# Kernel tuning notes

Hardware: AMD Instinct MI355X
Metric: run time of the kernel (lower is better)

Reference implementation:

```python
"""One layer of a hybrid bidirectional encoder trunk, applied to two request groups with shared weights.

Layer = [adaLN-modulated pre-RMSNorm -> parallel token mixers (differential attention with T5 relative bias + QK-norm,
bidirectional chunked GLA) from ONE combined input projection -> per-branch projection to D_MODEL -> per-channel
sigmoid-gated merge -> ONE output projection -> adaLN gate + residual] then
[adaLN-modulated pre-RMSNorm -> squared-ReLU MLP -> adaLN gate + residual].

Inputs:  x_prompt (BATCH, SEQ, D_MODEL), x_sample (DEC_BATCH, DEC_SEQ, D_MODEL),
         c_prompt (BATCH, D_MODEL), c_sample (DEC_BATCH, D_MODEL), weights (per-layer weights stacked on a DEPTH axis).
Outputs: (y_prompt (BATCH, SEQ, D_MODEL), y_sample (DEC_BATCH, DEC_SEQ, D_MODEL)).
"""
import math
import jax, jax.numpy as jnp
from jax import lax
import numpy as np

D_MODEL = 1024
BATCH = 1
SEQ = 16384
DEPTH = 1
DEC_BATCH = 16
DEC_SEQ = 2048

HEAD_DIM_A = 64
V_DIM_A = 2 * HEAD_DIM_A
N_HEADS_A = D_MODEL // V_DIM_A
D_A = N_HEADS_A * V_DIM_A
QK_A = N_HEADS_A * 2 * HEAD_DIM_A
Q_BLOCK = 128
N_HEADS_B = 4
DK_B = D_MODEL // 2
DV_B = D_MODEL
KEY_DIM_B = DK_B // N_HEADS_B
V_DIM_B = DV_B // N_HEADS_B
GATE_RANK = 16
GATE_NORM = 16.0
CHUNK = 64
N_BUCKETS = 32
MAX_DISTANCE = 128
D_FF = 4 * D_MODEL
EPS = 1e-6

IN_SPLIT = [QK_A, QK_A, D_A, DK_B, DK_B, DV_B, DV_B, GATE_RANK, GATE_RANK, D_MODEL, D_MODEL]
IN_OFFSETS = [int(v) for v in np.cumsum(IN_SPLIT)[:-1]]
D_IN = int(sum(IN_SPLIT))


def rms_norm(x, g):
    xf = x.astype(jnp.float32)
    y = xf * lax.rsqrt(jnp.mean(xf * xf, axis=-1, keepdims=True) + EPS)
    return (y * g.astype(jnp.float32)).astype(x.dtype)


def t5_bucket(rel):
    """Bidirectional T5 bucket of rel = key_pos - query_pos (int32)."""
    nb = N_BUCKETS // 2
    max_exact = nb // 2
    ret = (rel > 0).astype(jnp.int32) * nb
    n = jnp.abs(rel)
    nf = jnp.maximum(n, 1).astype(jnp.float32)
    large = max_exact + (jnp.log(nf / max_exact) / math.log(MAX_DISTANCE / max_exact)
                         * (nb - max_exact)).astype(jnp.int32)
    large = jnp.minimum(large, nb - 1)
    return ret + jnp.where(n < max_exact, n, large)


def diff_attention(q, k, v, lam, rel_bias):
    """q, k: (B,S,H,2,dh) QK-normed; v: (B,S,H,dv); returns (B,S,H,dv).
    Full bidirectional attention, swept over 128-query blocks."""
    B, S = q.shape[0], q.shape[1]
    nblk = S // Q_BLOCK
    scale = HEAD_DIM_A ** -0.5
    qb = q.reshape(B, nblk, Q_BLOCK, N_HEADS_A, 2, HEAD_DIM_A).transpose(1, 0, 2, 3, 4, 5)
    kpos = jnp.arange(S, dtype=jnp.int32)
    vf = v.astype(jnp.float32)

    def one_block(args):
        q_blk, i = args
        qpos = i * Q_BLOCK + jnp.arange(Q_BLOCK, dtype=jnp.int32)
        bias = rel_bias[t5_bucket(kpos[None, :] - qpos[:, None])]
        bias = bias.transpose(2, 0, 1).astype(jnp.float32)
        s = jnp.einsum('bqhmd,bkhmd->bmhqk', q_blk, k).astype(jnp.float32) * scale + bias
        p = jax.nn.softmax(s, axis=-1)
        w = p[:, 0] - lam * p[:, 1]
        return jnp.einsum('bhqk,bkhd->bqhd', w, vf)

    o = lax.map(one_block, (qb, jnp.arange(nblk, dtype=jnp.int32)))
    return o.transpose(1, 0, 2, 3, 4).reshape(B, S, N_HEADS_A, V_DIM_A)


def gla_scan(q, k, v, g):
    """One-direction chunked GLA. q,k,g: (B,S,H,dk) float32 (g = log decay <= 0); v: (B,S,H,dv).
    Recurrence S_t = diag(exp g_t) S_{t-1} + k_t v_t^T, o_t = q_t S_t."""
    B, S, H, dk = q.shape
    dv = v.shape[-1]
    nc = S // CHUNK

    def to_chunks(t):
        return t.reshape(B, nc, CHUNK, H, t.shape[-1]).transpose(1, 0, 3, 2, 4)

    mask = jnp.tril(jnp.ones((CHUNK, CHUNK), dtype=bool))[:, :, None]

    def step(state, inp):
        qc, kc, vc, gc = inp
        b = jnp.cumsum(gc, axis=2)
        o_inter = jnp.einsum('bhcd,bhde->bhce', qc * jnp.exp(b), state)
        diff = b[:, :, :, None, :] - b[:, :, None, :, :]
        decay = jnp.where(mask, jnp.exp(jnp.minimum(diff, 0.0)), 0.0)
        a = jnp.einsum('bhid,bhjd,bhijd->bhij', qc, kc, decay)
        o = o_inter + jnp.einsum('bhij,bhje->bhie', a, vc)
        b_last = b[:, :, -1:, :]
        state = (jnp.exp(b_last[:, :, 0, :, None]) * state
                 + jnp.einsum('bhjd,bhje->bhde', kc * jnp.exp(b_last - b), vc))
        return state, o

    s0 = jnp.zeros((B, H, dk, dv), jnp.float32)
    _, o = lax.scan(step, s0, (to_chunks(q), to_chunks(k), to_chunks(v), to_chunks(g)))
    return o.transpose(1, 0, 3, 2, 4).reshape(B, S, H, dv)


def bidirectional_gla(q, k, v, g_fwd, g_bwd):
    o_f = gla_scan(q, k, v, g_fwd)
    flip = lambda t: jnp.flip(t, axis=1)
    o_b = flip(gla_scan(flip(q), flip(k), flip(v), flip(g_bwd)))
    return o_f + o_b


def encoder_layer(x, c, layer_idx, rel_bias, w_ada, b_ada, norm1_g, w_in, q_norm_g, k_norm_g,
                  lam_q1, lam_k1, lam_q2, lam_k2, subln_g, w_gate_f, b_gate_f, w_gate_b, b_gate_b,
                  gla_norm_g, w_branch_a, w_branch_b, w_out, norm2_g, w_up, w_down):
    B, S, _ = x.shape
    mod = jax.nn.silu(c) @ w_ada + b_ada
    shift1, scale1, gate1, shift2, scale2, gate2 = jnp.split(mod, 6, axis=-1)

    h = rms_norm(x, norm1_g) * (1.0 + scale1[:, None]) + shift1[:, None]
    proj = h @ w_in
    qa, ka, va, qg, kg, vg, og, lr_f, lr_b, ga, gb = jnp.split(proj, IN_OFFSETS, axis=-1)

    lambda_init = 0.8 - 0.6 * math.exp(-0.3 * layer_idx)
    lam = (jnp.exp(jnp.sum(lam_q1.astype(jnp.float32) * lam_k1.astype(jnp.float32)))
           - jnp.exp(jnp.sum(lam_q2.astype(jnp.float32) * lam_k2.astype(jnp.float32))) + lambda_init)
    qa = rms_norm(qa.reshape(B, S, N_HEADS_A, 2, HEAD_DIM_A), q_norm_g)
    ka = rms_norm(ka.reshape(B, S, N_HEADS_A, 2, HEAD_DIM_A), k_norm_g)
    oa = diff_attention(qa, ka, va.reshape(B, S, N_HEADS_A, V_DIM_A), lam, rel_bias)
    oa = (rms_norm(oa, subln_g) * (1.0 - lambda_init)).astype(x.dtype)
    ya = oa.reshape(B, S, D_A) @ w_branch_a

    f32 = jnp.float32
    g_f = jax.nn.log_sigmoid((lr_f @ w_gate_f + b_gate_f).astype(f32)) / GATE_NORM
    g_b = jax.nn.log_sigmoid((lr_b @ w_gate_b + b_gate_b).astype(f32)) / GATE_NORM
    hk = lambda t: t.reshape(B, S, N_HEADS_B, KEY_DIM_B)
    ob = bidirectional_gla(hk(qg.astype(f32)) * KEY_DIM_B ** -0.5, hk(kg.astype(f32)),
                           vg.astype(f32).reshape(B, S, N_HEADS_B, V_DIM_B), hk(g_f), hk(g_b))
    ob = rms_norm(ob, gla_norm_g) * jax.nn.silu(og.astype(f32)).reshape(B, S, N_HEADS_B, V_DIM_B)
    yb = ob.astype(x.dtype).reshape(B, S, DV_B) @ w_branch_b

    merged = jax.nn.sigmoid(ga) * ya + jax.nn.sigmoid(gb) * yb
    x = x + gate1[:, None] * (merged @ w_out)

    h2 = rms_norm(x, norm2_g) * (1.0 + scale2[:, None]) + shift2[:, None]
    u = jax.nn.relu(h2 @ w_up)
    x = x + gate2[:, None] * ((u * u) @ w_down)
    return x


def setup_inputs(seed: int = 0) -> dict:
    key = jax.random.key(seed)
    ks = jax.random.split(key, 32)
    nrm = lambda k, shape, s: jax.random.normal(k, shape, jnp.float32) * s
    L = DEPTH
    return {
        "x_prompt": nrm(ks[0], (BATCH, SEQ, D_MODEL), 1.0),
        "x_sample": nrm(ks[1], (DEC_BATCH, DEC_SEQ, D_MODEL), 1.0),
        "c_prompt": nrm(ks[2], (BATCH, D_MODEL), 1.0),
        "c_sample": nrm(ks[3], (DEC_BATCH, D_MODEL), 1.0),
        "rel_bias": nrm(ks[4], (N_BUCKETS, N_HEADS_A), 0.5),
        "w_ada": nrm(ks[5], (L, D_MODEL, 6 * D_MODEL), 0.2 * D_MODEL ** -0.5),
        "b_ada": nrm(ks[6], (L, 6 * D_MODEL), 0.02),
        "norm1_g": 1.0 + nrm(ks[7], (L, D_MODEL), 0.02),
        "w_in": nrm(ks[8], (L, D_MODEL, D_IN), D_MODEL ** -0.5),
        "q_norm_g": 1.0 + nrm(ks[9], (L, HEAD_DIM_A), 0.02),
        "k_norm_g": 1.0 + nrm(ks[10], (L, HEAD_DIM_A), 0.02),
        "lam_q1": nrm(ks[11], (L, HEAD_DIM_A), 0.1),
        "lam_k1": nrm(ks[12], (L, HEAD_DIM_A), 0.1),
        "lam_q2": nrm(ks[13], (L, HEAD_DIM_A), 0.1),
        "lam_k2": nrm(ks[14], (L, HEAD_DIM_A), 0.1),
        "subln_g": 1.0 + nrm(ks[15], (L, V_DIM_A), 0.02),
        "w_gate_f": nrm(ks[16], (L, GATE_RANK, DK_B), GATE_RANK ** -0.5),
        "b_gate_f": nrm(ks[17], (L, DK_B), 0.1),
        "w_gate_b": nrm(ks[18], (L, GATE_RANK, DK_B), GATE_RANK ** -0.5),
        "b_gate_b": nrm(ks[19], (L, DK_B), 0.1),
        "gla_norm_g": 1.0 + nrm(ks[20], (L, V_DIM_B), 0.02),
        "w_branch_a": nrm(ks[21], (L, D_A, D_MODEL), D_A ** -0.5),
        "w_branch_b": nrm(ks[22], (L, DV_B, D_MODEL), DV_B ** -0.5),
        "w_out": nrm(ks[23], (L, D_MODEL, D_MODEL), D_MODEL ** -0.5),
        "norm2_g": 1.0 + nrm(ks[24], (L, D_MODEL), 0.02),
        "w_up": nrm(ks[25], (L, D_MODEL, D_FF), D_MODEL ** -0.5),
        "w_down": nrm(ks[26], (L, D_FF, D_MODEL), D_FF ** -0.5),
    }


def reference(x_prompt, x_sample, c_prompt, c_sample, rel_bias, w_ada, b_ada, norm1_g, w_in,
              q_norm_g, k_norm_g, lam_q1, lam_k1, lam_q2, lam_k2, subln_g, w_gate_f, b_gate_f,
              w_gate_b, b_gate_b, gla_norm_g, w_branch_a, w_branch_b, w_out, norm2_g, w_up, w_down):
    def run_trunk(x, c):
        for l in range(DEPTH):
            x = encoder_layer(x, c, l, rel_bias, w_ada[l], b_ada[l], norm1_g[l], w_in[l],
                              q_norm_g[l], k_norm_g[l], lam_q1[l], lam_k1[l], lam_q2[l], lam_k2[l],
                              subln_g[l], w_gate_f[l], b_gate_f[l], w_gate_b[l], b_gate_b[l],
                              gla_norm_g[l], w_branch_a[l], w_branch_b[l], w_out[l], norm2_g[l],
                              w_up[l], w_down[l])
        return x

    y_prompt = run_trunk(x_prompt, c_prompt)
    y_sample = run_trunk(x_sample, c_sample)
    return (y_prompt, y_sample)
```

## Files before the change

kernel.hip:

```cpp
#include <hip/hip_runtime.h>
#include <hip/hip_cooperative_groups.h>
#include <cstdint>
#include <cstdio>
namespace cg = cooperative_groups;

#ifndef ONE_LAUNCH
#define ONE_LAUNCH 0
#endif

#define DI __device__ __forceinline__
typedef unsigned short bf16_t;
typedef short bf16x8 __attribute__((ext_vector_type(8)));
typedef float f32x16 __attribute__((ext_vector_type(16)));
typedef float f32x4 __attribute__((ext_vector_type(4)));
typedef float f32x2 __attribute__((ext_vector_type(2)));
typedef unsigned u32x4 __attribute__((ext_vector_type(4)));
typedef unsigned u32x2 __attribute__((ext_vector_type(2)));
typedef __bf16 bf16v2 __attribute__((ext_vector_type(2)));
#define OPAQUE(x) asm volatile("" : "+v"(x))
#define MFMA32(a, b, c) __builtin_amdgcn_mfma_f32_32x32x16_bf16((a), (b), (c), 0, 0, 0)

constexpr int TOKG = 16384;
constexpr int NPROJ = 6144;
constexpr float EPSN = 1e-6f;
constexpr float LOG2E = 1.4426950408889634f;
constexpr float QSCALE = 0.125f * LOG2E;

constexpr size_t MiB = 1024 * 1024;
constexpr size_t OFF_WIN = 0;
constexpr size_t OFF_WA = OFF_WIN + (size_t)8320 * 1024 * 2;
constexpr size_t OFF_WB = OFF_WA + 2 * MiB;
constexpr size_t OFF_WO = OFF_WB + 2 * MiB;
constexpr size_t OFF_WUP = OFF_WO + 2 * MiB;
constexpr size_t OFF_WDN = OFF_WUP + 8 * MiB;
constexpr size_t OFF_MOD = OFF_WDN + 8 * MiB;
constexpr size_t OFF_MISC = OFF_MOD + 512 * 1024;
constexpr size_t OFF_H = OFF_MISC + 4096;
constexpr size_t OFF_PROJ = OFF_H + 32 * MiB;
constexpr size_t OFF_VAT = OFF_PROJ + 192 * MiB;
constexpr size_t OFF_VGT = OFF_VAT + 32 * MiB;
constexpr size_t OFF_LR = OFF_VGT + 32 * MiB;
constexpr size_t OFF_GQ = OFF_LR + 2 * MiB;
constexpr size_t OFF_GK = OFF_GQ + 32 * MiB;
constexpr size_t OFF_GKT = OFF_GK + 32 * MiB;
constexpr size_t OFF_GE = OFF_GKT + 32 * MiB;
constexpr size_t OFF_OA = OFF_GE + 1 * MiB;
constexpr size_t WS_TOTAL = OFF_OA + 32 * MiB;

struct Params {
  const float *x_prompt, *x_sample, *c_prompt, *c_sample, *rel_bias, *w_ada, *b_ada, *norm1_g, *w_in, *q_norm_g, *k_norm_g,
      *lam_q1, *lam_k1, *lam_q2, *lam_k2, *subln_g, *w_gate_f, *b_gate_f, *w_gate_b, *b_gate_b, *gla_norm_g, *w_branch_a,
      *w_branch_b, *w_out, *norm2_g, *w_up, *w_down;
  float* out;
  char* ws;
};

DI float bf2f(bf16_t v) { return __uint_as_float(((unsigned)v) << 16); }
DI unsigned pk_bf16(float lo, float hi) { f32x2 v = {lo, hi}; bf16v2 b = __builtin_convertvector(v, bf16v2); return __builtin_bit_cast(unsigned, b); }
DI bf16_t f2bf(float x) { return (bf16_t)(pk_bf16(x, 0.f) & 0xffffu); }
DI int crow(int r, int h) { return (r & 3) + 8 * (r >> 2) + 4 * h; }
DI float sigmoidf_(float x) { return 1.f / (1.f + __expf(-x)); }
DI int permpos(int t) { return (t & ~12) | ((t & 4) << 1) | ((t & 8) >> 1); }
DI float half_sum32(float v) {
  v += __shfl_xor(v, 1); v += __shfl_xor(v, 2); v += __shfl_xor(v, 4); v += __shfl_xor(v, 8); v += __shfl_xor(v, 16); return v;
}
DI void zero_acc(f32x16 (&acc)[2][2]) {
#pragma unroll
  for (int a = 0; a < 2; ++a)
#pragma unroll
    for (int b = 0; b < 2; ++b)
#pragma unroll
      for (int r = 0; r < 16; ++r) acc[a][b][r] = 0.f;
}

struct GroupInfo { int S, nseq, b0; const float* x; float* out; };
DI GroupInfo group_info(const Params& p, int g) {
  GroupInfo gi;
  if (g == 0) { gi.S = 16384; gi.nseq = 1; gi.b0 = 0; gi.x = p.x_prompt; }
  else { gi.S = 2048; gi.nseq = 8; gi.b0 = 1 + (g - 1) * 8; gi.x = p.x_sample + (size_t)(g - 1) * TOKG * 1024; }
  gi.out = p.out + (size_t)g * TOKG * 1024;
  return gi;
}
DI int row_batch(const GroupInfo& gi, int row) { return gi.b0 + (gi.nseq == 1 ? 0 : (row >> 11)); }

template <bool SWAP>
DI void gemm_tile(const bf16_t* __restrict__ A, int lda, const bf16_t* __restrict__ Bt, int ldb, int K, f32x16 (&acc)[2][2], bf16_t* As, bf16_t* Bs) {
  const int tid = threadIdx.x, lane = tid & 63, wave = tid >> 6, wm = wave >> 1, wn = wave & 1;
  const int lr = tid >> 3, lc = (tid & 7) * 8;
  const bf16_t* ga = A + (size_t)lr * lda + lc;
  const bf16_t* gb = Bt + (size_t)lr * ldb + lc;
  u32x4 ra[4], rb[4];
#pragma unroll
  for (int i = 0; i < 4; ++i) { ra[i] = *(const u32x4*)(ga + (size_t)(32 * i) * lda); rb[i] = *(const u32x4*)(gb + (size_t)(32 * i) * ldb); }
  const int fr = lane & 31, fk = (lane >> 5) * 8;
  const bf16_t* pa = As + (wm * 64 + fr) * 72 + fk;
  const bf16_t* pb = Bs + (wn * 64 + fr) * 72 + fk;
  for (int k0 = 0; k0 < K; k0 += 64) {
    __syncthreads();
#pragma unroll
    for (int i = 0; i < 4; ++i) { *(u32x4*)(As + (lr + 32 * i) * 72 + lc) = ra[i]; *(u32x4*)(Bs + (lr + 32 * i) * 72 + lc) = rb[i]; }
    __syncthreads();
    if (k0 + 64 < K) {
#pragma unroll
      for (int i = 0; i < 4; ++i) { ra[i] = *(const u32x4*)(ga + (size_t)(32 * i) * lda + k0 + 64); rb[i] = *(const u32x4*)(gb + (size_t)(32 * i) * ldb + k0 + 64); }
    }
#pragma unroll
    for (int s = 0; s < 4; ++s) {
      const bf16x8 a0 = *(const bf16x8*)(pa + s * 16), a1 = *(const bf16x8*)(pa + 32 * 72 + s * 16);
      const bf16x8 b0 = *(const bf16x8*)(pb + s * 16), b1 = *(const bf16x8*)(pb + 32 * 72 + s * 16);
      if (SWAP) {
        acc[0][0] = MFMA32(b0, a0, acc[0][0]); acc[0][1] = MFMA32(b1, a0, acc[0][1]);
        acc[1][0] = MFMA32(b0, a1, acc[1][0]); acc[1][1] = MFMA32(b1, a1, acc[1][1]);
      } else {
        acc[0][0] = MFMA32(a0, b0, acc[0][0]); acc[0][1] = MFMA32(a0, b1, acc[0][1]);
        acc[1][0] = MFMA32(a1, b0, acc[1][0]); acc[1][1] = MFMA32(a1, b1, acc[1][1]);
      }
    }
  }
}

struct TileSched {
  int j, step, total, NT, xcd, simple;
  DI TileSched(int bid, int nb, int NT_) {
    NT = NT_;
    if ((nb & 7) == 0) { xcd = bid & 7; j = bid >> 3; step = nb >> 3; total = 16 * NT; simple = 0; }
    else { xcd = 0; j = bid; step = nb; total = 128 * NT; simple = 1; }
  }
  DI bool next(int& mt, int& nt) {
    if (j >= total) return false;
    if (simple) { mt = j & 127; nt = j >> 7; }
    else { const int half = j / (8 * NT), jj = j - half * 8 * NT; mt = xcd * 16 + half * 8 + (jj & 7); nt = jj >> 3; }
    j += step; return true;
  }
};

DI int win_src_col(int n) { return n < 6144 ? n : (n < 8192 ? n + 32 : (n < 8224 ? n - 2048 : -1)); }

DI void transpose_tile(const float* __restrict__ W, int ldw, bf16_t* __restrict__ Wt, int K, int kt, int nt, bool is_win, float* sm) {
  const int tid = threadIdx.x, c = tid & 63, r0 = tid >> 6;
  const int n = nt * 64 + c; const int src = is_win ? win_src_col(n) : n;
  __syncthreads();
#pragma unroll
  for (int i = 0; i < 16; ++i) { const int k = r0 + 4 * i; sm[k * 65 + c] = (src >= 0) ? W[(size_t)(kt * 64 + k) * ldw + src] : 0.f; }
  __syncthreads();
#pragma unroll
  for (int i = 0; i < 16; ++i) { const int nn = r0 + 4 * i; Wt[(size_t)(nt * 64 + nn) * K + kt * 64 + c] = f2bf(sm[c * 65 + nn]); }
}

DI void mod_item(const Params& p, int cgi, char* smem) {
  float* tab = (float*)smem;
  float* red = tab + 17 * 512;
  float* mod = (float*)(p.ws + OFF_MOD);
  const int tid = threadIdx.x, cl = tid & 63, kq = tid >> 6, col = cgi * 64 + cl;
  float acc[17];
#pragma unroll
  for (int b = 0; b < 17; ++b) acc[b] = 0.f;
  for (int pass = 0; pass < 2; ++pass) {
    __syncthreads();
    for (int i = tid; i < 17 * 512; i += 256) {
      const int b = i >> 9, k = pass * 512 + (i & 511);
      const float cv = (b == 0) ? p.c_prompt[k] : p.c_sample[(b - 1) * 1024 + k];
      tab[i] = cv / (1.f + __expf(-cv));
    }
    __syncthreads();
    for (int kk = 0; kk < 128; ++kk) {
      const int k = kq * 128 + kk;
      const float w = p.w_ada[(size_t)(pass * 512 + k) * 6144 + col];
#pragma unroll
      for (int b = 0; b < 17; ++b) acc[b] += tab[b * 512 + k] * w;
    }
  }
  __syncthreads();
#pragma unroll
  for (int b = 0; b < 17; ++b) red[(kq * 17 + b) * 64 + cl] = acc[b];
  __syncthreads();
  for (int i = tid; i < 17 * 64; i += 256) {
    const int b = i >> 6, c = i & 63;
    const float s = red[(0 * 17 + b) * 64 + c] + red[(1 * 17 + b) * 64 + c] + red[(2 * 17 + b) * 64 + c] + red[(3 * 17 + b) * 64 + c];
    mod[b * 6144 + cgi * 64 + c] = s + p.b_ada[cgi * 64 + c];
  }
}

DI void phase_prologue(const Params& p, char* smem, int bid, int nb) {
  constexpr int N0 = 96, N1 = N0 + 2080, N2 = N1 + 256, N3 = N2 + 256, N4 = N3 + 256, N5 = N4 + 1024, N6 = N5 + 1024;
  for (int it = bid; it < N6 + 1; it += nb) {
    if (it < N0) mod_item(p, it, smem);
    else if (it < N1) { const int t = it - N0; transpose_tile(p.w_in, 8224, (bf16_t*)(p.ws + OFF_WIN), 1024, t & 15, t >> 4, true, (float*)smem); }
    else if (it < N2) { const int t = it - N1; transpose_tile(p.w_branch_a, 1024, (bf16_t*)(p.ws + OFF_WA), 1024, t & 15, t >> 4, false, (float*)smem); }
    else if (it < N3) { const int t = it - N2; transpose_tile(p.w_branch_b, 1024, (bf16_t*)(p.ws + OFF_WB), 1024, t & 15, t >> 4, false, (float*)smem); }
    else if (it < N4) { const int t = it - N3; transpose_tile(p.w_out, 1024, (bf16_t*)(p.ws + OFF_WO), 1024, t & 15, t >> 4, false, (float*)smem); }
    else if (it < N5) { const int t = it - N4; transpose_tile(p.w_up, 4096, (bf16_t*)(p.ws + OFF_WUP), 1024, t & 15, t >> 4, false, (float*)smem); }
    else if (it < N6) { const int t = it - N5; transpose_tile(p.w_down, 1024, (bf16_t*)(p.ws + OFF_WDN), 4096, t & 63, t >> 6, false, (float*)smem); }
    else {
      int* ctr = (int*)(p.ws + OFF_MISC);
      if (threadIdx.x < 4) ctr[threadIdx.x] = 0;
      if (threadIdx.x >= 64 && threadIdx.x < 128) {
        const int l = threadIdx.x - 64;
        float a = p.lam_q1[l] * p.lam_k1[l], b = p.lam_q2[l] * p.lam_k2[l];
#pragma unroll
        for (int m = 32; m >= 1; m >>= 1) { a += __shfl_xor(a, m); b += __shfl_xor(b, m); }
        if (l == 0) *(float*)(p.ws + OFF_MISC + 64) = __expf(a) - __expf(b) + 0.2f;
      }
    }
  }
}

DI void phase_modnorm(const Params& p, int g, const float* xin, const float* gvec, int shift_off, int scale_off, int bid, int nb) {
  const GroupInfo gi = group_info(p, g);
  const float* mod = (const float*)(p.ws + OFF_MOD);
  bf16_t* hout = (bf16_t*)(p.ws + OFF_H);
  const int lane = threadIdx.x & 63, wave = threadIdx.x >> 6;
  for (int row = bid * 4 + wave; row < TOKG; row += nb * 4) {
    const int b = row_batch(gi, row);
    const float* xr = xin + (size_t)row * 1024;
    f32x4 v[4]; float ss = 0.f;
#pragma unroll
    for (int i = 0; i < 4; ++i) { v[i] = *(const f32x4*)(xr + i * 256 + lane * 4); ss += v[i][0] * v[i][0] + v[i][1] * v[i][1] + v[i][2] * v[i][2] + v[i][3] * v[i][3]; }
#pragma unroll
    for (int m = 32; m >= 1; m >>= 1) ss += __shfl_xor(ss, m);
    const float rs = rsqrtf(ss * (1.f / 1024.f) + EPSN);
#pragma unroll
    for (int i = 0; i < 4; ++i) {
      const int c = i * 256 + lane * 4;
      const f32x4 gv = *(const f32x4*)(gvec + c), sc = *(const f32x4*)(mod + b * 6144 + scale_off + c), sh = *(const f32x4*)(mod + b * 6144 + shift_off + c);
      f32x4 y;
#pragma unroll
      for (int e = 0; e < 4; ++e) y[e] = v[i][e] * rs * gv[e] * (1.f + sc[e]) + sh[e];
      u32x2 o; o.x = pk_bf16(y[0], y[1]); o.y = pk_bf16(y[2], y[3]);
      *(u32x2*)(hout + (size_t)row * 1024 + c) = o;
    }
  }
}

DI void phase_gemm1(const Params& p, int g, char* smem, int bid, int nb) {
  bf16_t* As = (bf16_t*)smem; bf16_t* Bs = As + 128 * 72;
  const bf16_t* H = (const bf16_t*)(p.ws + OFF_H); const bf16_t* W = (const bf16_t*)(p.ws + OFF_WIN);
  bf16_t* proj = (bf16_t*)(p.ws + OFF_PROJ); bf16_t* vaT = (bf16_t*)(p.ws + OFF_VAT); bf16_t* vgT = (bf16_t*)(p.ws + OFF_VGT);
  float* lrb = (float*)(p.ws + OFF_LR);
  const int lane = threadIdx.x & 63, wave = threadIdx.x >> 6, wm_ = wave >> 1, wn_ = wave & 1, h_ = lane >> 5, l31_ = lane & 31;
  TileSched ts(bid, nb, 65);
  int mt, nt;
  while (ts.next(mt, nt)) {
    f32x16 acc[2][2]; zero_acc(acc);
    const bool swp = (nt >= 16 && nt < 24) || (nt >= 32 && nt < 40);
    const bf16_t* A = H + (size_t)mt * 128 * 1024; const bf16_t* B = W + (size_t)nt * 128 * 1024;
    if (swp) gemm_tile<true>(A, 1024, B, 1024, 1024, acc, As, Bs); else gemm_tile<false>(A, 1024, B, 1024, 1024, acc, As, Bs);
    int wm = wm_, wn = wn_, h = h_, l31 = l31_; OPAQUE(wm); OPAQUE(wn); OPAQUE(h); OPAQUE(l31);
    const int row0 = mt * 128;
    bf16_t* projt = proj + (size_t)row0 * NPROJ;
    if (nt < 16) {
      const float* gn = (nt < 8) ? p.q_norm_g : p.k_norm_g; const float sc = (nt < 8) ? QSCALE : 1.f;
      const float g0 = gn[l31] * sc, g1 = gn[32 + l31] * sc;
#pragma unroll
      for (int mi = 0; mi < 2; ++mi)
#pragma unroll
        for (int r = 0; r < 16; ++r) {
          const float a0 = acc[mi][0][r], a1 = acc[mi][1][r];
          const float ss = half_sum32(a0 * a0 + a1 * a1);
          const float rs = rsqrtf(ss * (1.f / 64.f) + EPSN);
          bf16_t* dst = projt + (wm * 64 + mi * 32 + crow(r, h)) * NPROJ + nt * 128 + wn * 64 + l31;
          dst[0] = f2bf(a0 * rs * g0); dst[32] = f2bf(a1 * rs * g1);
        }
    } else if (nt < 24) {
#pragma unroll
      for (int mi = 0; mi < 2; ++mi) {
        const int pp = permpos(row0 + wm * 64 + mi * 32 + l31);
#pragma unroll
        for (int ni = 0; ni < 2; ++ni)
#pragma unroll
          for (int r = 0; r < 16; ++r) { const int n = (nt - 16) * 128 + wn * 64 + ni * 32 + crow(r, h); vaT[(size_t)n * TOKG + pp] = f2bf(acc[mi][ni][r]); }
      }
    } else if (nt < 40 && nt >= 32) {
#pragma unroll
      for (int mi = 0; mi < 2; ++mi) {
        const int tok = row0 + wm * 64 + mi * 32 + l31, chunk = tok >> 6, tk = tok & 63;
#pragma unroll
        for (int ni = 0; ni < 2; ++ni)
#pragma unroll
          for (int r = 0; r < 16; ++r) {
            const int n = (nt - 32) * 128 + wn * 64 + ni * 32 + crow(r, h); const int hd = n >> 8, dv = n & 255;
            vgT[((size_t)(hd * 256 + chunk) * 256 + dv) * 64 + tk] = f2bf(acc[mi][ni][r]);
          }
      }
    } else if (nt < 64) {
      const int coff = (nt < 32) ? nt * 128 - 1024 : nt * 128 - 2048;
      const int mode = (nt < 32) ? 0 : (nt < 48 ? 1 : 2);
#pragma unroll
      for (int mi = 0; mi < 2; ++mi)
#pragma unroll
        for (int ni = 0; ni < 2; ++ni)
#pragma unroll
          for (int r = 0; r < 16; ++r) {
            float v = acc[mi][ni][r];
            if (mode == 1) v = v * sigmoidf_(v); else if (mode == 2) v = sigmoidf_(v);
            projt[(wm * 64 + mi * 32 + crow(r, h)) * NPROJ + coff + wn * 64 + ni * 32 + l31] = f2bf(v);
          }
    } else {
      if (wn == 0) {
#pragma unroll
        for (int mi = 0; mi < 2; ++mi)
#pragma unroll
          for (int r = 0; r < 16; ++r) (lrb + (size_t)row0 * 32)[(wm * 64 + mi * 32 + crow(r, h)) * 32 + l31] = acc[mi][0][r];
      }
    }
  }
}

DI float logsig16(float z) { return (fminf(z, 0.f) - __logf(1.f + __expf(-fabsf(z)))) * (1.f / 16.f); }

DI void phase_gla_prep(const Params& p, int g, char* smem, int bid, int nb) {
  float* lrs = (float*)smem;
  float* tot = lrs + 1024;
  const bf16_t* proj = (const bf16_t*)(p.ws + OFF_PROJ); const float* lrb = (const float*)(p.ws + OFF_LR);
  bf16_t* gq = (bf16_t*)(p.ws + OFF_GQ); bf16_t* gk = (bf16_t*)(p.ws + OFF_GK); bf16_t* gkt = (bf16_t*)(p.ws + OFF_GKT); float* ge = (float*)(p.ws + OFF_GE);
  const int tid = threadIdx.x, d = tid & 127, half = tid >> 7;
  for (int item = bid; item < 2048; item += nb) {
    const int c = item & 255, head = (item >> 8) & 3, dir = item >> 10, dd = head * 128 + d;
    __syncthreads();
#pragma unroll
    for (int i = 0; i < 4; ++i) { const int idx = tid + 256 * i; lrs[idx] = lrb[(size_t)(c * 64 + (idx >> 4)) * 32 + dir * 16 + (idx & 15)]; }
    const float* wgp = dir ? p.w_gate_b : p.w_gate_f;
    float wg[16];
#pragma unroll
    for (int r = 0; r < 16; ++r) wg[r] = wgp[r * 512 + dd];
    const float bg = (dir ? p.b_gate_b : p.b_gate_f)[dd];
    __syncthreads();
    float tsum = 0.f;
    for (int tt = 0; tt < 32; ++tt) {
      const float* l = lrs + (half * 32 + tt) * 16; float z = bg;
#pragma unroll
      for (int r = 0; r < 16; ++r) z += l[r] * wg[r];
      tsum += logsig16(z);
    }
    tot[half * 128 + d] = tsum;
    __syncthreads();
    const float t0 = tot[d], t1 = tot[128 + d], TOTAL = t0 + t1;
    float run = half ? t0 : 0.f;
    const size_t blk = (size_t)((dir * 4 + head) * 256 + c);
    unsigned ktp[16];
#pragma unroll
    for (int tt = 0; tt < 32; ++tt) {
      const int t = half * 32 + tt;
      const float* l = lrs + t * 16; float z = bg;
#pragma unroll
      for (int r = 0; r < 16; ++r) z += l[r] * wg[r];
      const float gv = logsig16(z);
      const float b = dir ? (TOTAL - run) : (run + gv);
      run += gv;
      const size_t tg = (size_t)c * 64 + t;
      const float qv = bf2f(proj[tg * NPROJ + 2048 + dd]), kv = bf2f(proj[tg * NPROJ + 2560 + dd]);
      const float qt = qv * __expf(b) * 0.08838834764831845f, kt = kv * __expf(-b);
      gq[(blk * 64 + t) * 128 + d] = f2bf(qt);
      const bf16_t kb = f2bf(kt);
      gk[(blk * 64 + t) * 128 + d] = kb;
      if (tt & 1) ktp[tt >> 1] |= ((unsigned)kb) << 16; else ktp[tt >> 1] = kb;
    }
    bf16_t* kd = gkt + (blk * 128 + d) * 64 + half * 32;
#pragma unroll
    for (int q = 0; q < 4; ++q) { u32x4 v = {ktp[4 * q], ktp[4 * q + 1], ktp[4 * q + 2], ktp[4 * q + 3]}; *(u32x4*)(kd + 8 * q) = v; }
    if (half == 0) ge[blk * 128 + d] = __expf(TOTAL);
  }
}

DI void gla_scan_unit(const Params& p, int g, int u, char* smem) {
  const GroupInfo gi = group_info(p, g);
  bf16_t* St = (bf16_t*)smem;
  bf16_t* Am = St + 64 * 136;
  const int slice = u & 3, dir = (u >> 2) & 1, head = (u >> 3) & 3, seq = u >> 5;
  const int nchunk = gi.S >> 6, chunk0 = seq * nchunk;
  const int tid = threadIdx.x, lane = tid & 63, wave = tid >> 6, wi = wave >> 1, wd = wave & 1, h = lane >> 5, l31 = lane & 31;
  const bf16_t* gq = (const bf16_t*)(p.ws + OFF_GQ); const bf16_t* gk = (const bf16_t*)(p.ws + OFF_GK); const bf16_t* gkt = (const bf16_t*)(p.ws + OFF_GKT);
  const float* ge = (const float*)(p.ws + OFF_GE); const bf16_t* vgT = (const bf16_t*)(p.ws + OFF_VGT);
  bf16_t* od = (bf16_t*)gi.out + (size_t)dir * TOKG * 1024;
  __syncthreads();
  for (int i = tid; i < 64 * 136 / 2; i += 256) ((unsigned*)St)[i] = 0u;
  f32x16 Sacc[2];
#pragma unroll
  for (int t = 0; t < 2; ++t)
#pragma unroll
    for (int r = 0; r < 16; ++r) Sacc[t][r] = 0.f;
  __syncthreads();
  for (int step = 0; step < nchunk; ++step) {
    const int cgk = chunk0 + (dir ? nchunk - 1 - step : step);
    const size_t blk = (size_t)((dir * 4 + head) * 256 + cgk);
    const bf16_t* gq_c = gq + blk * 8192; const bf16_t* gk_c = gk + blk * 8192; const bf16_t* gkt_c = gkt + blk * 8192;
    const bf16_t* vt_c = vgT + ((size_t)(head * 256 + cgk) * 256 + slice * 64) * 64;
    const float* e_c = ge + blk * 128;
    bf16x8 qf[8], kf[8], vf[4];
#pragma unroll
    for (int s = 0; s < 8; ++s) { qf[s] = *(const bf16x8*)(gq_c + (wi * 32 + l31) * 128 + s * 16 + h * 8); kf[s] = *(const bf16x8*)(gk_c + (wd * 32 + l31) * 128 + s * 16 + h * 8); }
#pragma unroll
    for (int s = 0; s < 4; ++s) vf[s] = *(const bf16x8*)(vt_c + (wd * 32 + l31) * 64 + s * 16 + h * 8);
    f32x16 X;
#pragma unroll
    for (int r = 0; r < 16; ++r) X[r] = 0.f;
#pragma unroll
    for (int s = 0; s < 8; ++s) X = MFMA32(kf[s], qf[s], X);
    {
      const int gi_ = wi * 32 + l31;
#pragma unroll
      for (int q4 = 0; q4 < 4; ++q4) {
        float v[4];
#pragma unroll
        for (int e = 0; e < 4; ++e) { const int gj = wd * 32 + 8 * q4 + 4 * h + e; const bool keep = dir ? (gj >= gi_) : (gj <= gi_); v[e] = keep ? X[4 * q4 + e] : 0.f; }
        u32x2 o; o.x = pk_bf16(v[0], v[1]); o.y = pk_bf16(v[2], v[3]);
        *(u32x2*)(Am + gi_ * 72 + wd * 32 + 8 * q4 + 4 * h) = o;
      }
    }
    f32x16 o;
#pragma unroll
    for (int r = 0; r < 16; ++r) o[r] = 0.f;
#pragma unroll
    for (int s = 0; s < 8; ++s) { const bf16x8 sf = *(const bf16x8*)(St + (wd * 32 + l31) * 136 + s * 16 + h * 8); o = MFMA32(qf[s], sf, o); }
    __syncthreads();
#pragma unroll
    for (int s = 0; s < 4; ++s) { const bf16x8 af = *(const bf16x8*)(Am + (wi * 32 + l31) * 72 + s * 16 + h * 8); o = MFMA32(af, vf[s], o); }
    {
      const size_t tokb = (size_t)cgk * 64 + wi * 32;
#pragma unroll
      for (int r = 0; r < 16; ++r) od[(tokb + crow(r, h)) * 1024 + head * 256 + slice * 64 + wd * 32 + l31] = f2bf(o[r]);
    }
#pragma unroll
    for (int t = 0; t < 2; ++t) {
      const int dkb = 2 * wi + t;
#pragma unroll
      for (int s = 0; s < 4; ++s) { const bf16x8 ktf = *(const bf16x8*)(gkt_c + (dkb * 32 + l31) * 64 + s * 16 + h * 8); Sacc[t] = MFMA32(ktf, vf[s], Sacc[t]); }
#pragma unroll
      for (int q4 = 0; q4 < 4; ++q4) { const f32x4 ev = *(const f32x4*)(e_c + dkb * 32 + 8 * q4 + 4 * h);
#pragma unroll
        for (int e = 0; e < 4; ++e) Sacc[t][4 * q4 + e] *= ev[e]; }
    }
    __syncthreads();
#pragma unroll
    for (int t = 0; t < 2; ++t) {
      const int dkb = 2 * wi + t;
#pragma unroll
      for (int q4 = 0; q4 < 4; ++q4) {
        u32x2 w; w.x = pk_bf16(Sacc[t][4 * q4], Sacc[t][4 * q4 + 1]); w.y = pk_bf16(Sacc[t][4 * q4 + 2], Sacc[t][4 * q4 + 3]);
        *(u32x2*)(St + (wd * 32 + l31) * 136 + dkb * 32 + 8 * q4 + 4 * h) = w;
      }
    }
    __syncthreads();
  }
}

DI int t5_bucket(int rel) {
  const int n = rel < 0 ? -rel : rel; int b;
  if (n < 8) b = n; else b = 8 + (n >= 12) + (n >= 16) + (n >= 23) + (n >= 32) + (n >= 46) + (n >= 64) + (n >= 91);
  if (b > 15) b = 15;
  return b + (rel > 0 ? 16 : 0);
}

DI void attn_item(const Params& p, int g, int item, char* smem, float lam) {
  const GroupInfo gi = group_info(p, g);
  const int S = gi.S, nq = S >> 7;
  const int seq = item / (8 * nq), rem = item - seq * 8 * nq, hd = rem / nq, qt = rem - hd * nq;
  const int sb = seq * S, q0 = qt * 128;
  bf16_t* Ks = (bf16_t*)smem;
  bf16_t* Vs = Ks + 2 * 32 * 72;
  float* tab = (float*)(Vs + 2 * 128 * 40);
  const bf16_t* proj = (const bf16_t*)(p.ws + OFF_PROJ); const bf16_t* vaT = (const bf16_t*)(p.ws + OFF_VAT); bf16_t* oa = (bf16_t*)(p.ws + OFF_OA);
  const int tid = threadIdx.x, lane = tid & 63, wave = tid >> 6, h_ = lane >> 5, l31_ = lane & 31;
  __syncthreads();
  for (int i = tid; i < 257; i += 256) tab[i] = p.rel_bias[t5_bucket(i - 128) * 8 + hd] * LOG2E;
  const bf16_t* qrow = proj + (size_t)(sb + q0 + wave * 32 + l31_) * NPROJ + hd * 128 + h_ * 8;
  const int kr0 = tid >> 3, kc = (tid & 7) * 8;
  const int vr0 = tid >> 2, vc = (tid & 3) * 8;
  const bf16_t* vsrc = vaT + (size_t)(hd * 128 + vr0) * TOKG + sb + vc;
  const int nsteps = S >> 5;
  const int qw0 = q0 + wave * 32;
#pragma unroll 1
  for (int m = 0; m < 2; ++m) {
    bf16x8 qf[4];
#pragma unroll
    for (int s = 0; s < 4; ++s) qf[s] = *(const bf16x8*)(qrow + m * 64 + s * 16);
    f32x16 O[4];
#pragma unroll
    for (int dt = 0; dt < 4; ++dt)
#pragma unroll
      for (int r = 0; r < 16; ++r) O[dt][r] = 0.f;
    float ls = 0.f;
    const bf16_t* ksrc = proj + (size_t)(sb + kr0) * NPROJ + 1024 + hd * 128 + m * 64 + kc;
    u32x4 rk, rv[2];
    rk = *(const u32x4*)(ksrc);
    rv[0] = *(const u32x4*)(vsrc); rv[1] = *(const u32x4*)(vsrc + (size_t)64 * TOKG);
    __syncthreads();
    *(u32x4*)(Ks + kr0 * 72 + kc) = rk;
    *(u32x4*)(Vs + vr0 * 40 + vc) = rv[0]; *(u32x4*)(Vs + (vr0 + 64) * 40 + vc) = rv[1];
    __syncthreads();
    for (int st = 0; st < nsteps; ++st) {
      const int buf = st & 1, k0 = st * 32, h = h_, l31 = l31_;
      if (st + 1 < nsteps) {
        rk = *(const u32x4*)(ksrc + (size_t)(k0 + 32) * NPROJ);
        const bf16_t* vs2 = vsrc + (k0 + 32);
        rv[0] = *(const u32x4*)(vs2); rv[1] = *(const u32x4*)(vs2 + (size_t)64 * TOKG);
      }
      const bf16_t* Kb = Ks + buf * 32 * 72; const bf16_t* Vb = Vs + buf * 128 * 40;
      const int rmin = k0 - (qw0 + 31), rmax = k0 + 31 - qw0;
      const int rel0 = k0 - (qw0 + l31) + 128;
      f32x16 X;
#pragma unroll
      for (int r = 0; r < 16; ++r) X[r] = 0.f;
#pragma unroll
      for (int s = 0; s < 4; ++s) { const bf16x8 kf = *(const bf16x8*)(Kb + l31 * 72 + s * 16 + h * 8); X = MFMA32(kf, qf[s], X); }
      if (rmin >= 128 || rmax <= -128) {
        const float bc = (rmin >= 128) ? tab[256] : tab[0];
#pragma unroll
        for (int r = 0; r < 16; ++r) X[r] = __builtin_amdgcn_exp2f(X[r] + bc);
      } else {
#pragma unroll
        for (int r = 0; r < 16; ++r) { int idx = rel0 + crow(r, h); idx = idx < 0 ? 0 : (idx > 256 ? 256 : idx); X[r] = __builtin_amdgcn_exp2f(X[r] + tab[idx]); }
      }
      float sum = 0.f;
#pragma unroll
      for (int r = 0; r < 16; ++r) sum += X[r];
      ls += sum;
      bf16x8 pf[2];
#pragma unroll
      for (int s2 = 0; s2 < 2; ++s2) {
        u32x4 w; w.x = pk_bf16(X[8 * s2], X[8 * s2 + 1]); w.y = pk_bf16(X[8 * s2 + 2], X[8 * s2 + 3]); w.z = pk_bf16(X[8 * s2 + 4], X[8 * s2 + 5]); w.w = pk_bf16(X[8 * s2 + 6], X[8 * s2 + 7]);
        pf[s2] = __builtin_bit_cast(bf16x8, w);
      }
#pragma unroll
      for (int s2 = 0; s2 < 2; ++s2)
#pragma unroll
        for (int dt = 0; dt < 4; ++dt) {
          const bf16x8 vf = *(const bf16x8*)(Vb + (dt * 32 + l31) * 40 + s2 * 16 + h * 8);
          O[dt] = MFMA32(pf[s2], vf, O[dt]);
        }
      if (st + 1 < nsteps) {
        bf16_t* Kn = Ks + (buf ^ 1) * 32 * 72; bf16_t* Vn = Vs + (buf ^ 1) * 128 * 40;
        *(u32x4*)(Kn + kr0 * 72 + kc) = rk;
        *(u32x4*)(Vn + vr0 * 40 + vc) = rv[0]; *(u32x4*)(Vn + (vr0 + 64) * 40 + vc) = rv[1];
      }
      __syncthreads();
    }
    ls += __shfl_xor(ls, 32);
    int h = h_, l31 = l31_; OPAQUE(h); OPAQUE(l31);
    bf16_t* obase = oa + (size_t)(sb + q0 + wave * 32) * 1024 + hd * 128 + l31;
    if (m == 0) {
      const float inv = 1.f / ls;
#pragma unroll
      for (int r = 0; r < 16; ++r) {
        const float a = __shfl(inv, crow(r, h));
#pragma unroll
        for (int dt = 0; dt < 4; ++dt) obase[crow(r, h) * 1024 + dt * 32] = f2bf(O[dt][r] * a);
        asm volatile("" ::: "memory");
      }
    } else {
      const float inv = lam / ls;
      float sg[4];
#pragma unroll
      for (int dt = 0; dt < 4; ++dt) sg[dt] = p.subln_g[dt * 32 + l31] * 0.8f;
#pragma unroll
      for (int r = 0; r < 16; ++r) {
        const float a = __shfl(inv, crow(r, h));
        float f[4]; float ss = 0.f;
#pragma unroll
        for (int dt = 0; dt < 4; ++dt) { f[dt] = bf2f(obase[crow(r, h) * 1024 + dt * 32]) - O[dt][r] * a; ss += f[dt] * f[dt]; }
        ss = half_sum32(ss);
        const float rs = rsqrtf(ss * (1.f / 128.f) + EPSN);
#pragma unroll
        for (int dt = 0; dt < 4; ++dt) obase[crow(r, h) * 1024 + dt * 32] = f2bf(f[dt] * rs * sg[dt]);
        asm volatile("" ::: "memory");
      }
    }
  }
}

DI void phase_mixers(const Params& p, int g, char* smem, int* s_item) {
  const GroupInfo gi = group_info(p, g);
  int* ctr = (int*)(p.ws + OFF_MISC) + g;
  const float lam = *(const float*)(p.ws + OFF_MISC + 64);
  const int nscan = gi.nseq * 32, total = nscan + 1024;
  for (;;) {
    __syncthreads();
    if (threadIdx.x == 0) *s_item = atomicAdd(ctr, 1);
    __syncthreads();
    const int item = *s_item;
    if (item >= total) break;
#if defined(MIX_ONLY) && MIX_ONLY == 1
    gla_scan_unit(p, g, item, smem);
#elif defined(MIX_ONLY) && MIX_ONLY == 2
    attn_item(p, g, item, smem, lam);
#else
    if (item < nscan) gla_scan_unit(p, g, item, smem); else attn_item(p, g, item - nscan, smem, lam);
#endif
  }
}

DI void phase_gla_norm(const Params& p, int g, int bid, int nb) {
  const GroupInfo gi = group_info(p, g);
  const bf16_t* of = (const bf16_t*)gi.out; const bf16_t* ob = of + (size_t)TOKG * 1024;
  const bf16_t* proj = (const bf16_t*)(p.ws + OFF_PROJ); bf16_t* dst = (bf16_t*)(p.ws + OFF_H);
  const int lane = threadIdx.x & 63, wave = threadIdx.x >> 6;
  const f32x4 gn = *(const f32x4*)(p.gla_norm_g + lane * 4);
  for (int it = bid * 4 + wave; it < TOKG * 4; it += nb * 4) {
    const int tok = it >> 2, head = it & 3;
    const size_t base = (size_t)tok * 1024 + head * 256 + lane * 4;
    const u32x2 a = *(const u32x2*)(of + base), b = *(const u32x2*)(ob + base), c = *(const u32x2*)(proj + (size_t)tok * NPROJ + 3072 + head * 256 + lane * 4);
    float v[4], og[4];
    v[0] = __uint_as_float(a.x << 16) + __uint_as_float(b.x << 16); v[1] = __uint_as_float(a.x & 0xffff0000u) + __uint_as_float(b.x & 0xffff0000u);
    v[2] = __uint_as_float(a.y << 16) + __uint_as_float(b.y << 16); v[3] = __uint_as_float(a.y & 0xffff0000u) + __uint_as_float(b.y & 0xffff0000u);
    og[0] = __uint_as_float(c.x << 16); og[1] = __uint_as_float(c.x & 0xffff0000u); og[2] = __uint_as_float(c.y << 16); og[3] = __uint_as_float(c.y & 0xffff0000u);
    float ss = v[0] * v[0] + v[1] * v[1] + v[2] * v[2] + v[3] * v[3];
#pragma unroll
    for (int m = 32; m >= 1; m >>= 1) ss += __shfl_xor(ss, m);
    const float rs = rsqrtf(ss * (1.f / 256.f) + EPSN);
    u32x2 o; o.x = pk_bf16(v[0] * rs * gn[0] * og[0], v[1] * rs * gn[1] * og[1]); o.y = pk_bf16(v[2] * rs * gn[2] * og[2], v[3] * rs * gn[3] * og[3]);
    *(u32x2*)(dst + base) = o;
  }
}

DI void phase_merge(const Params& p, int g, char* smem, int bid, int nb) {
  bf16_t* As = (bf16_t*)smem; bf16_t* Bs = As + 128 * 72;
  const bf16_t* OA = (const bf16_t*)(p.ws + OFF_OA); const bf16_t* OB = (const bf16_t*)(p.ws + OFF_H);
  const bf16_t* WA = (const bf16_t*)(p.ws + OFF_WA); const bf16_t* WB = (const bf16_t*)(p.ws + OFF_WB);
  const bf16_t* proj = (const bf16_t*)(p.ws + OFF_PROJ); bf16_t* mg = (bf16_t*)(p.ws + OFF_GQ);
  const int lane = threadIdx.x & 63, wave = threadIdx.x >> 6, wm_ = wave >> 1, wn_ = wave & 1, h_ = lane >> 5, l31_ = lane & 31;
  TileSched ts(bid, nb, 8);
  int mt, nt;
  while (ts.next(mt, nt)) {
    f32x16 acc[2][2]; zero_acc(acc);
    gemm_tile<false>(OA + (size_t)mt * 128 * 1024, 1024, WA + (size_t)nt * 128 * 1024, 1024, 1024, acc, As, Bs);
    int wm = wm_, wn = wn_, h = h_, l31 = l31_; OPAQUE(wm); OPAQUE(wn); OPAQUE(h); OPAQUE(l31);
    const bf16_t* pt = proj + (size_t)mt * 128 * NPROJ; bf16_t* mgt = mg + (size_t)mt * 128 * 1024;
#pragma unroll
    for (int mi = 0; mi < 2; ++mi)
#pragma unroll
      for (int ni = 0; ni < 2; ++ni)
#pragma unroll
        for (int r = 0; r < 16; ++r) {
          const int off = (wm * 64 + mi * 32 + crow(r, h)) * NPROJ + nt * 128 + wn * 64 + ni * 32 + l31;
          const float sga = bf2f(pt[off + 4096]), sgb = fmaxf(bf2f(pt[off + 5120]), 1e-20f);
          acc[mi][ni][r] *= sga / sgb;
          if ((r & 3) == 3) asm volatile("" ::: "memory");
        }
    gemm_tile<false>(OB + (size_t)mt * 128 * 1024, 1024, WB + (size_t)nt * 128 * 1024, 1024, 1024, acc, As, Bs);
    OPAQUE(wm); OPAQUE(wn); OPAQUE(h); OPAQUE(l31);
#pragma unroll
    for (int mi = 0; mi < 2; ++mi)
#pragma unroll
      for (int ni = 0; ni < 2; ++ni)
#pragma unroll
        for (int r = 0; r < 16; ++r) {
          const int rl = wm * 64 + mi * 32 + crow(r, h), cl = nt * 128 + wn * 64 + ni * 32 + l31;
          mgt[rl * 1024 + cl] = f2bf(acc[mi][ni][r] * fmaxf(bf2f(pt[rl * NPROJ + cl + 5120]), 1e-20f));
          if ((r & 3) == 3) asm volatile("" ::: "memory");
        }
  }
}

DI void phase_outproj(const Params& p, int g, char* smem, int bid, int nb) {
  const GroupInfo gi = group_info(p, g);
  bf16_t* As = (bf16_t*)smem; bf16_t* Bs = As + 128 * 72;
  const bf16_t* MG = (const bf16_t*)(p.ws + OFF_GQ); const bf16_t* WO = (const bf16_t*)(p.ws + OFF_WO);
  const float* mod = (const float*)(p.ws + OFF_MOD);
  const int lane = threadIdx.x & 63, wave = threadIdx.x >> 6, wm_ = wave >> 1, wn_ = wave & 1, h_ = lane >> 5, l31_ = lane & 31;
  TileSched ts(bid, nb, 8);
  int mt, nt;
  while (ts.next(mt, nt)) {
    f32x16 acc[2][2]; zero_acc(acc);
    gemm_tile<false>(MG + (size_t)mt * 128 * 1024, 1024, WO + (size_t)nt * 128 * 1024, 1024, 1024, acc, As, Bs);
    int wm = wm_, wn = wn_, h = h_, l31 = l31_; OPAQUE(wm); OPAQUE(wn); OPAQUE(h); OPAQUE(l31);
    const int b = row_batch(gi, mt * 128);
    const float* xt = gi.x + (size_t)mt * 128 * 1024; float* ot = gi.out + (size_t)mt * 128 * 1024;
#pragma unroll
    for (int ni = 0; ni < 2; ++ni) {
      const int col = nt * 128 + wn * 64 + ni * 32 + l31;
      const float gt = mod[b * 6144 + 2048 + col];
#pragma unroll
      for (int mi = 0; mi < 2; ++mi) {
#pragma unroll
        for (int r = 0; r < 16; ++r) {
          const int off = (wm * 64 + mi * 32 + crow(r, h)) * 1024 + col;
          ot[off] = xt[off] + gt * acc[mi][ni][r];
        }
        asm volatile("" ::: "memory");
      }
    }
  }
}

DI void phase_up(const Params& p, int g, char* smem, int bid, int nb) {
  bf16_t* As = (bf16_t*)smem; bf16_t* Bs = As + 128 * 72;
  const bf16_t* H2 = (const bf16_t*)(p.ws + OFF_H); const bf16_t* WU = (const bf16_t*)(p.ws + OFF_WUP); bf16_t* U = (bf16_t*)(p.ws + OFF_PROJ);
  const int lane = threadIdx.x & 63, wave = threadIdx.x >> 6, wm_ = wave >> 1, wn_ = wave & 1, h_ = lane >> 5, l31_ = lane & 31;
  TileSched ts(bid, nb, 32);
  int mt, nt;
  while (ts.next(mt, nt)) {
    f32x16 acc[2][2]; zero_acc(acc);
    gemm_tile<false>(H2 + (size_t)mt * 128 * 1024, 1024, WU + (size_t)nt * 128 * 1024, 1024, 1024, acc, As, Bs);
    int wm = wm_, wn = wn_, h = h_, l31 = l31_; OPAQUE(wm); OPAQUE(wn); OPAQUE(h); OPAQUE(l31);
#pragma unroll
    for (int mi = 0; mi < 2; ++mi)
#pragma unroll
      for (int ni = 0; ni < 2; ++ni)
#pragma unroll
        for (int r = 0; r < 16; ++r) {
          const float v = fmaxf(acc[mi][ni][r], 0.f);
          (U + (size_t)mt * 128 * 4096)[(wm * 64 + mi * 32 + crow(r, h)) * 4096 + nt * 128 + wn * 64 + ni * 32 + l31] = f2bf(v * v);
        }
  }
}

DI void phase_down(const Params& p, int g, char* smem, int bid, int nb) {
  const GroupInfo gi = group_info(p, g);
  bf16_t* As = (bf16_t*)smem; bf16_t* Bs = As + 128 * 72;
  const bf16_t* U = (const bf16_t*)(p.ws + OFF_PROJ); const bf16_t* WD = (const bf16_t*)(p.ws + OFF_WDN);
  const float* mod = (const float*)(p.ws + OFF_MOD);
  const int lane = threadIdx.x & 63, wave = threadIdx.x >> 6, wm_ = wave >> 1, wn_ = wave & 1, h_ = lane >> 5, l31_ = lane & 31;
  TileSched ts(bid, nb, 8);
  int mt, nt;
  while (ts.next(mt, nt)) {
    f32x16 acc[2][2]; zero_acc(acc);
    gemm_tile<false>(U + (size_t)mt * 128 * 4096, 4096, WD + (size_t)nt * 128 * 4096, 4096, 4096, acc, As, Bs);
    int wm = wm_, wn = wn_, h = h_, l31 = l31_; OPAQUE(wm); OPAQUE(wn); OPAQUE(h); OPAQUE(l31);
    const int b = row_batch(gi, mt * 128);
    float* ot = gi.out + (size_t)mt * 128 * 1024;
#pragma unroll
    for (int ni = 0; ni < 2; ++ni) {
      const int col = nt * 128 + wn * 64 + ni * 32 + l31;
      const float gt = mod[b * 6144 + 5120 + col];
#pragma unroll
      for (int mi = 0; mi < 2; ++mi) {
#pragma unroll
        for (int r = 0; r < 16; ++r) {
          const int off = (wm * 64 + mi * 32 + crow(r, h)) * 1024 + col;
          ot[off] += gt * acc[mi][ni][r];
        }
        asm volatile("" ::: "memory");
      }
    }
  }
}

constexpr int SMEM_BYTES = 17 * 512 * 4 + 4 * 17 * 64 * 4;

DI void run_phase(const Params& p, int ph, int g, char* smem, int* s_item, int bid, int nb) {
  switch (ph) {
    case 0: phase_prologue(p, smem, bid, nb); break;
    case 1: { const GroupInfo gi = group_info(p, g); phase_modnorm(p, g, gi.x, p.norm1_g, 0, 1024, bid, nb); } break;
    case 2: phase_gemm1(p, g, smem, bid, nb); break;
    case 3: phase_gla_prep(p, g, smem, bid, nb); break;
    case 4: phase_mixers(p, g, smem, s_item); break;
    case 5: phase_gla_norm(p, g, bid, nb); break;
    case 6: phase_merge(p, g, smem, bid, nb); break;
    case 7: phase_outproj(p, g, smem, bid, nb); break;
    case 8: { const GroupInfo gi = group_info(p, g); phase_modnorm(p, g, gi.out, p.norm2_g, 3072, 4096, bid, nb); } break;
    case 9: phase_up(p, g, smem, bid, nb); break;
    case 10: phase_down(p, g, smem, bid, nb); break;
    default: break;
  }
}

template <int PH>
__global__ void __launch_bounds__(256, 2) k_phase(Params p, int g) {
  __shared__ __attribute__((aligned(16))) char smem[SMEM_BYTES];
  __shared__ int s_item;
  run_phase(p, PH, g, smem, &s_item, blockIdx.x, gridDim.x);
}
template <int PH> static void launch_phase(const Params& p, int g, hipStream_t stream) { k_phase<PH><<<512, 256, 0, stream>>>(p, g); }

#if ONE_LAUNCH
__global__ void __launch_bounds__(256, 2) k_mega(Params p) {
  __shared__ __attribute__((aligned(16))) char smem[SMEM_BYTES];
  __shared__ int s_item;
  cg::grid_group grid = cg::this_grid();
  const int bid = blockIdx.x, nb = gridDim.x;
  run_phase(p, 0, 0, smem, &s_item, bid, nb);
  grid.sync();
  for (int g = 0; g < 3; ++g) {
    for (int ph = 1; ph <= 10; ++ph) {
      run_phase(p, ph, g, smem, &s_item, bid, nb);
      grid.sync();
    }
  }
}
#endif

extern "C" void kernel_launch(void* const* d_in, const int* in_sizes, int n_in, void* d_out, int out_size, void* d_ws, size_t ws_size, hipStream_t stream) {
  Params p{};
  const float** pp = (const float**)&p;
  for (int i = 0; i < 27; ++i) pp[i] = (const float*)d_in[i];
  p.out = (float*)d_out;
  p.ws = (char*)d_ws;
  if (ws_size < WS_TOTAL) { fprintf(stderr, "workspace too small: %zu < %zu\n", ws_size, (size_t)WS_TOTAL); return; }
#if ONE_LAUNCH
  static int grid_blocks = 0;
  if (!grid_blocks) {
    int dev = 0, cus = 0, per_cu = 0;
    hipGetDevice(&dev);
    hipDeviceGetAttribute(&cus, hipDeviceAttributeMultiprocessorCount, dev);
    hipOccupancyMaxActiveBlocksPerMultiprocessor(&per_cu, k_mega, 256, 0);
    if (per_cu > 2) per_cu = 2;
    grid_blocks = cus * per_cu;
  }
  void* args[] = {&p};
  hipError_t e = hipLaunchCooperativeKernel((void*)k_mega, dim3(grid_blocks), dim3(256), args, 0, stream);
  if (e != hipSuccess) fprintf(stderr, "cooperative launch failed: %s (grid %d)\n", hipGetErrorString(e), grid_blocks);
#else
  launch_phase<0>(p, 0, stream);
  for (int g = 0; g < 3; ++g) {
    launch_phase<1>(p, g, stream); launch_phase<2>(p, g, stream); launch_phase<3>(p, g, stream); launch_phase<4>(p, g, stream); launch_phase<5>(p, g, stream);
    launch_phase<6>(p, g, stream); launch_phase<7>(p, g, stream); launch_phase<8>(p, g, stream); launch_phase<9>(p, g, stream); launch_phase<10>(p, g, stream);
  }
#endif
}
```

Before: 8.309 ms.

## Switch to cooperative megakernel with hierarchical XCD barrier and pipelined GEMM loads

Enables the single persistent cooperative launch and replaces grid.sync with a custom two-level per-XCD atomic barrier. It also fuses the next group's modnorm into the down phase to remove one barrier, double-buffers GEMM register prefetch two K-steps ahead, and splits attention items per differential half into separate output buffers. Smaller pieces: ds_swizzle/permlane reductions, a hardware-slot-based thread id, occupancy raised to 3 blocks per CU, and batched w_ada loads. This is meant to cut launch and synchronisation overhead, but it risks extra register pressure and correctness hazards in the hand-rolled barrier.

```diff
diff --git a/kernel.hip b/kernel.hip
--- a/kernel.hip
+++ b/kernel.hip
@@ -5,7 +5,7 @@
 namespace cg = cooperative_groups;
 
 #ifndef ONE_LAUNCH
-#define ONE_LAUNCH 0
+#define ONE_LAUNCH 1
 #endif
 
 #define DI __device__ __forceinline__
@@ -18,6 +18,13 @@
 typedef unsigned u32x2 __attribute__((ext_vector_type(2)));
 typedef __bf16 bf16v2 __attribute__((ext_vector_type(2)));
 #define OPAQUE(x) asm volatile("" : "+v"(x))
+__shared__ int g_wave_tab[64];
+__device__ __forceinline__ unsigned hw_slot() { return (unsigned)__builtin_amdgcn_s_getreg((5 << 11) | 4) & 63u; }
+__device__ __forceinline__ void TID_init() { if ((threadIdx.x & 63) == 0) g_wave_tab[hw_slot()] = (int)(threadIdx.x >> 6); __syncthreads(); }
+__device__ __forceinline__ int TID() {
+  int lane = (int)__builtin_amdgcn_mbcnt_hi(~0u, __builtin_amdgcn_mbcnt_lo(~0u, 0u));
+  int t = g_wave_tab[hw_slot()] * 64 + lane; asm volatile("" : "+v"(t)); return t;
+}
 #define MFMA32(a, b, c) __builtin_amdgcn_mfma_f32_32x32x16_bf16((a), (b), (c), 0, 0, 0)
 
 constexpr int TOKG = 16384;
@@ -35,7 +42,8 @@
 constexpr size_t OFF_WDN = OFF_WUP + 8 * MiB;
 constexpr size_t OFF_MOD = OFF_WDN + 8 * MiB;
 constexpr size_t OFF_MISC = OFF_MOD + 512 * 1024;
-constexpr size_t OFF_H = OFF_MISC + 4096;
+constexpr size_t OFF_BAR = OFF_MISC + 4096;
+constexpr size_t OFF_H = OFF_MISC + 32768;
 constexpr size_t OFF_PROJ = OFF_H + 32 * MiB;
 constexpr size_t OFF_VAT = OFF_PROJ + 192 * MiB;
 constexpr size_t OFF_VGT = OFF_VAT + 32 * MiB;
@@ -45,7 +53,8 @@
 constexpr size_t OFF_GKT = OFF_GK + 32 * MiB;
 constexpr size_t OFF_GE = OFF_GKT + 32 * MiB;
 constexpr size_t OFF_OA = OFF_GE + 1 * MiB;
-constexpr size_t WS_TOTAL = OFF_OA + 32 * MiB;
+constexpr size_t OFF_OA2 = OFF_OA + 32 * MiB;
+constexpr size_t WS_TOTAL = OFF_OA2 + 32 * MiB;
 
 struct Params {
   const float *x_prompt, *x_sample, *c_prompt, *c_sample, *rel_bias, *w_ada, *b_ada, *norm1_g, *w_in, *q_norm_g, *k_norm_g,
@@ -61,9 +70,12 @@
 DI int crow(int r, int h) { return (r & 3) + 8 * (r >> 2) + 4 * h; }
 DI float sigmoidf_(float x) { return 1.f / (1.f + __expf(-x)); }
 DI int permpos(int t) { return (t & ~12) | ((t & 4) << 1) | ((t & 8) >> 1); }
+template <int M> DI float xor_swz(float v) { return __int_as_float(__builtin_amdgcn_ds_swizzle(__float_as_int(v), 0x1F | (M << 10))); }
 DI float half_sum32(float v) {
-  v += __shfl_xor(v, 1); v += __shfl_xor(v, 2); v += __shfl_xor(v, 4); v += __shfl_xor(v, 8); v += __shfl_xor(v, 16); return v;
-}
+  v += xor_swz<1>(v); v += xor_swz<2>(v); v += xor_swz<4>(v); v += xor_swz<8>(v); v += xor_swz<16>(v); return v;
+}
+DI float half_swap_sum(float v) { auto r = __builtin_amdgcn_permlane32_swap(__float_as_uint(v), __float_as_uint(v), false, false); return __uint_as_float(r[0]) + __uint_as_float(r[1]); }
+DI float wave_sum64(float v) { return half_swap_sum(half_sum32(v)); }
 DI void zero_acc(f32x16 (&acc)[2][2]) {
 #pragma unroll
   for (int a = 0; a < 2; ++a)
@@ -85,25 +97,19 @@
 
 template <bool SWAP>
 DI void gemm_tile(const bf16_t* __restrict__ A, int lda, const bf16_t* __restrict__ Bt, int ldb, int K, f32x16 (&acc)[2][2], bf16_t* As, bf16_t* Bs) {
-  const int tid = threadIdx.x, lane = tid & 63, wave = tid >> 6, wm = wave >> 1, wn = wave & 1;
+  const int tid = TID(), lane = tid & 63, wave = tid >> 6, wm = wave >> 1, wn = wave & 1;
   const int lr = tid >> 3, lc = (tid & 7) * 8;
   const bf16_t* ga = A + (size_t)lr * lda + lc;
   const bf16_t* gb = Bt + (size_t)lr * ldb + lc;
-  u32x4 ra[4], rb[4];
-#pragma unroll
-  for (int i = 0; i < 4; ++i) { ra[i] = *(const u32x4*)(ga + (size_t)(32 * i) * lda); rb[i] = *(const u32x4*)(gb + (size_t)(32 * i) * ldb); }
+  u32x4 ra0[4], rb0[4], ra1[4], rb1[4];
+#pragma unroll
+  for (int i = 0; i < 4; ++i) { ra0[i] = *(const u32x4*)(ga + (size_t)(32 * i) * lda); rb0[i] = *(const u32x4*)(gb + (size_t)(32 * i) * ldb); }
+#pragma unroll
+  for (int i = 0; i < 4; ++i) { ra1[i] = *(const u32x4*)(ga + (size_t)(32 * i) * lda + 64); rb1[i] = *(const u32x4*)(gb + (size_t)(32 * i) * ldb + 64); }
   const int fr = lane & 31, fk = (lane >> 5) * 8;
   const bf16_t* pa = As + (wm * 64 + fr) * 72 + fk;
   const bf16_t* pb = Bs + (wn * 64 + fr) * 72 + fk;
-  for (int k0 = 0; k0 < K; k0 += 64) {
-    __syncthreads();
-#pragma unroll
-    for (int i = 0; i < 4; ++i) { *(u32x4*)(As + (lr + 32 * i) * 72 + lc) = ra[i]; *(u32x4*)(Bs + (lr + 32 * i) * 72 + lc) = rb[i]; }
-    __syncthreads();
-    if (k0 + 64 < K) {
-#pragma unroll
-      for (int i = 0; i < 4; ++i) { ra[i] = *(const u32x4*)(ga + (size_t)(32 * i) * lda + k0 + 64); rb[i] = *(const u32x4*)(gb + (size_t)(32 * i) * ldb + k0 + 64); }
-    }
+  auto compute = [&]() __attribute__((always_inline)) {
 #pragma unroll
     for (int s = 0; s < 4; ++s) {
       const bf16x8 a0 = *(const bf16x8*)(pa + s * 16), a1 = *(const bf16x8*)(pa + 32 * 72 + s * 16);
@@ -116,6 +122,26 @@
         acc[1][0] = MFMA32(a1, b0, acc[1][0]); acc[1][1] = MFMA32(a1, b1, acc[1][1]);
       }
     }
+  };
+  for (int k0 = 0; k0 < K; k0 += 128) {
+    __syncthreads();
+#pragma unroll
+    for (int i = 0; i < 4; ++i) { *(u32x4*)(As + (lr + 32 * i) * 72 + lc) = ra0[i]; *(u32x4*)(Bs + (lr + 32 * i) * 72 + lc) = rb0[i]; }
+    __syncthreads();
+    if (k0 + 128 < K) {
+#pragma unroll
+      for (int i = 0; i < 4; ++i) { ra0[i] = *(const u32x4*)(ga + (size_t)(32 * i) * lda + k0 + 128); rb0[i] = *(const u32x4*)(gb + (size_t)(32 * i) * ldb + k0 + 128); }
+    }
+    compute();
+    __syncthreads();
+#pragma unroll
+    for (int i = 0; i < 4; ++i) { *(u32x4*)(As + (lr + 32 * i) * 72 + lc) = ra1[i]; *(u32x4*)(Bs + (lr + 32 * i) * 72 + lc) = rb1[i]; }
+    __syncthreads();
+    if (k0 + 192 < K) {
+#pragma unroll
+      for (int i = 0; i < 4; ++i) { ra1[i] = *(const u32x4*)(ga + (size_t)(32 * i) * lda + k0 + 192); rb1[i] = *(const u32x4*)(gb + (size_t)(32 * i) * ldb + k0 + 192); }
+    }
+    compute();
   }
 }
 
@@ -137,7 +163,7 @@
 DI int win_src_col(int n) { return n < 6144 ? n : (n < 8192 ? n + 32 : (n < 8224 ? n - 2048 : -1)); }
 
 DI void transpose_tile(const float* __restrict__ W, int ldw, bf16_t* __restrict__ Wt, int K, int kt, int nt, bool is_win, float* sm) {
-  const int tid = threadIdx.x, c = tid & 63, r0 = tid >> 6;
+  const int tid = TID(), c = tid & 63, r0 = tid >> 6;
   const int n = nt * 64 + c; const int src = is_win ? win_src_col(n) : n;
   __syncthreads();
 #pragma unroll
@@ -151,7 +177,7 @@
   float* tab = (float*)smem;
   float* red = tab + 17 * 512;
   float* mod = (float*)(p.ws + OFF_MOD);
-  const int tid = threadIdx.x, cl = tid & 63, kq = tid >> 6, col = cgi * 64 + cl;
+  const int tid = TID(), cl = tid & 63, kq = tid >> 6, col = cgi * 64 + cl;
   float acc[17];
 #pragma unroll
   for (int b = 0; b < 17; ++b) acc[b] = 0.f;
@@ -163,11 +189,16 @@
       tab[i] = cv / (1.f + __expf(-cv));
     }
     __syncthreads();
-    for (int kk = 0; kk < 128; ++kk) {
-      const int k = kq * 128 + kk;
-      const float w = p.w_ada[(size_t)(pass * 512 + k) * 6144 + col];
-#pragma unroll
-      for (int b = 0; b < 17; ++b) acc[b] += tab[b * 512 + k] * w;
+    for (int kk = 0; kk < 128; kk += 16) {
+      float w[16];
+#pragma unroll
+      for (int u = 0; u < 16; ++u) w[u] = p.w_ada[(size_t)(pass * 512 + kq * 128 + kk + u) * 6144 + col];
+#pragma unroll
+      for (int u = 0; u < 16; ++u) {
+        const int k = kq * 128 + kk + u;
+#pragma unroll
+        for (int b = 0; b < 17; ++b) acc[b] += tab[b * 512 + k] * w[u];
+      }
     }
   }
   __syncthreads();
@@ -193,13 +224,12 @@
     else if (it < N6) { const int t = it - N5; transpose_tile(p.w_down, 1024, (bf16_t*)(p.ws + OFF_WDN), 4096, t & 63, t >> 6, false, (float*)smem); }
     else {
       int* ctr = (int*)(p.ws + OFF_MISC);
-      if (threadIdx.x < 4) ctr[threadIdx.x] = 0;
-      if (threadIdx.x >= 64 && threadIdx.x < 128) {
-        const int l = threadIdx.x - 64;
+      if (TID() < 64) ctr[TID()] = 0;
+      if (TID() >= 64 && TID() < 128) {
+        const int l = TID() - 64;
         float a = p.lam_q1[l] * p.lam_k1[l], b = p.lam_q2[l] * p.lam_k2[l];
-#pragma unroll
-        for (int m = 32; m >= 1; m >>= 1) { a += __shfl_xor(a, m); b += __shfl_xor(b, m); }
-        if (l == 0) *(float*)(p.ws + OFF_MISC + 64) = __expf(a) - __expf(b) + 0.2f;
+        a = wave_sum64(a); b = wave_sum64(b);
+        if (l == 0) *(float*)(p.ws + OFF_MISC + 1024) = __expf(a) - __expf(b) + 0.2f;
       }
     }
   }
@@ -209,15 +239,14 @@
   const GroupInfo gi = group_info(p, g);
   const float* mod = (const float*)(p.ws + OFF_MOD);
   bf16_t* hout = (bf16_t*)(p.ws + OFF_H);
-  const int lane = threadIdx.x & 63, wave = threadIdx.x >> 6;
+  const int lane = TID() & 63, wave = TID() >> 6;
   for (int row = bid * 4 + wave; row < TOKG; row += nb * 4) {
     const int b = row_batch(gi, row);
     const float* xr = xin + (size_t)row * 1024;
     f32x4 v[4]; float ss = 0.f;
 #pragma unroll
     for (int i = 0; i < 4; ++i) { v[i] = *(const f32x4*)(xr + i * 256 + lane * 4); ss += v[i][0] * v[i][0] + v[i][1] * v[i][1] + v[i][2] * v[i][2] + v[i][3] * v[i][3]; }
-#pragma unroll
-    for (int m = 32; m >= 1; m >>= 1) ss += __shfl_xor(ss, m);
+    ss = wave_sum64(ss);
     const float rs = rsqrtf(ss * (1.f / 1024.f) + EPSN);
 #pragma unroll
     for (int i = 0; i < 4; ++i) {
@@ -237,7 +266,6 @@
   const bf16_t* H = (const bf16_t*)(p.ws + OFF_H); const bf16_t* W = (const bf16_t*)(p.ws + OFF_WIN);
   bf16_t* proj = (bf16_t*)(p.ws + OFF_PROJ); bf16_t* vaT = (bf16_t*)(p.ws + OFF_VAT); bf16_t* vgT = (bf16_t*)(p.ws + OFF_VGT);
   float* lrb = (float*)(p.ws + OFF_LR);
-  const int lane = threadIdx.x & 63, wave = threadIdx.x >> 6, wm_ = wave >> 1, wn_ = wave & 1, h_ = lane >> 5, l31_ = lane & 31;
   TileSched ts(bid, nb, 65);
   int mt, nt;
   while (ts.next(mt, nt)) {
@@ -245,7 +273,7 @@
     const bool swp = (nt >= 16 && nt < 24) || (nt >= 32 && nt < 40);
     const bf16_t* A = H + (size_t)mt * 128 * 1024; const bf16_t* B = W + (size_t)nt * 128 * 1024;
     if (swp) gemm_tile<true>(A, 1024, B, 1024, 1024, acc, As, Bs); else gemm_tile<false>(A, 1024, B, 1024, 1024, acc, As, Bs);
-    int wm = wm_, wn = wn_, h = h_, l31 = l31_; OPAQUE(wm); OPAQUE(wn); OPAQUE(h); OPAQUE(l31);
+    const int t_ = TID(); int wm = t_ >> 7, wn = (t_ >> 6) & 1, h = (t_ >> 5) & 1, l31 = t_ & 31;
     const int row0 = mt * 128;
     bf16_t* projt = proj + (size_t)row0 * NPROJ;
     if (nt < 16) {
@@ -313,7 +341,7 @@
   float* tot = lrs + 1024;
   const bf16_t* proj = (const bf16_t*)(p.ws + OFF_PROJ); const float* lrb = (const float*)(p.ws + OFF_LR);
   bf16_t* gq = (bf16_t*)(p.ws + OFF_GQ); bf16_t* gk = (bf16_t*)(p.ws + OFF_GK); bf16_t* gkt = (bf16_t*)(p.ws + OFF_GKT); float* ge = (float*)(p.ws + OFF_GE);
-  const int tid = threadIdx.x, d = tid & 127, half = tid >> 7;
+  const int tid = TID(), d = tid & 127, half = tid >> 7;
   for (int item = bid; item < 2048; item += nb) {
     const int c = item & 255, head = (item >> 8) & 3, dir = item >> 10, dd = head * 128 + d;
     __syncthreads();
@@ -337,27 +365,29 @@
     const float t0 = tot[d], t1 = tot[128 + d], TOTAL = t0 + t1;
     float run = half ? t0 : 0.f;
     const size_t blk = (size_t)((dir * 4 + head) * 256 + c);
-    unsigned ktp[16];
-#pragma unroll
-    for (int tt = 0; tt < 32; ++tt) {
-      const int t = half * 32 + tt;
-      const float* l = lrs + t * 16; float z = bg;
-#pragma unroll
-      for (int r = 0; r < 16; ++r) z += l[r] * wg[r];
-      const float gv = logsig16(z);
-      const float b = dir ? (TOTAL - run) : (run + gv);
-      run += gv;
-      const size_t tg = (size_t)c * 64 + t;
-      const float qv = bf2f(proj[tg * NPROJ + 2048 + dd]), kv = bf2f(proj[tg * NPROJ + 2560 + dd]);
-      const float qt = qv * __expf(b) * 0.08838834764831845f, kt = kv * __expf(-b);
-      gq[(blk * 64 + t) * 128 + d] = f2bf(qt);
-      const bf16_t kb = f2bf(kt);
-      gk[(blk * 64 + t) * 128 + d] = kb;
-      if (tt & 1) ktp[tt >> 1] |= ((unsigned)kb) << 16; else ktp[tt >> 1] = kb;
-    }
     bf16_t* kd = gkt + (blk * 128 + d) * 64 + half * 32;
-#pragma unroll
-    for (int q = 0; q < 4; ++q) { u32x4 v = {ktp[4 * q], ktp[4 * q + 1], ktp[4 * q + 2], ktp[4 * q + 3]}; *(u32x4*)(kd + 8 * q) = v; }
+#pragma unroll 1
+    for (int q = 0; q < 4; ++q) {
+      unsigned kp[4];
+#pragma unroll
+      for (int t8 = 0; t8 < 8; ++t8) {
+        const int t = half * 32 + q * 8 + t8;
+        const float* l = lrs + t * 16; float z = bg;
+#pragma unroll
+        for (int r = 0; r < 16; ++r) z += l[r] * wg[r];
+        const float gv = logsig16(z);
+        const float b = dir ? (TOTAL - run) : (run + gv);
+        run += gv;
+        const size_t tg = (size_t)c * 64 + t;
+        const float qv = bf2f(proj[tg * NPROJ + 2048 + dd]), kv = bf2f(proj[tg * NPROJ + 2560 + dd]);
+        const float qt = qv * __expf(b) * 0.08838834764831845f, kt = kv * __expf(-b);
+        gq[(blk * 64 + t) * 128 + d] = f2bf(qt);
+        const bf16_t kb = f2bf(kt);
+        gk[(blk * 64 + t) * 128 + d] = kb;
+        if (t8 & 1) kp[t8 >> 1] |= ((unsigned)kb) << 16; else kp[t8 >> 1] = kb;
+      }
+      u32x4 v = {kp[0], kp[1], kp[2], kp[3]}; *(u32x4*)(kd + 8 * q) = v;
+    }
     if (half == 0) ge[blk * 128 + d] = __expf(TOTAL);
   }
 }
@@ -368,7 +398,7 @@
   bf16_t* Am = St + 64 * 136;
   const int slice = u & 3, dir = (u >> 2) & 1, head = (u >> 3) & 3, seq = u >> 5;
   const int nchunk = gi.S >> 6, chunk0 = seq * nchunk;
-  const int tid = threadIdx.x, lane = tid & 63, wave = tid >> 6, wi = wave >> 1, wd = wave & 1, h = lane >> 5, l31 = lane & 31;
+  const int tid = TID(), lane = tid & 63, wave = tid >> 6, wi = wave >> 1, wd = wave & 1, h = lane >> 5, l31 = lane & 31;
   const bf16_t* gq = (const bf16_t*)(p.ws + OFF_GQ); const bf16_t* gk = (const bf16_t*)(p.ws + OFF_GK); const bf16_t* gkt = (const bf16_t*)(p.ws + OFF_GKT);
   const float* ge = (const float*)(p.ws + OFF_GE); const bf16_t* vgT = (const bf16_t*)(p.ws + OFF_VGT);
   bf16_t* od = (bf16_t*)gi.out + (size_t)dir * TOKG * 1024;
@@ -451,16 +481,15 @@
   return b + (rel > 0 ? 16 : 0);
 }
 
-DI void attn_item(const Params& p, int g, int item, char* smem, float lam) {
+DI void attn_item(const Params& p, int g, int seq, int hd, int qt, int m, char* smem) {
   const GroupInfo gi = group_info(p, g);
-  const int S = gi.S, nq = S >> 7;
-  const int seq = item / (8 * nq), rem = item - seq * 8 * nq, hd = rem / nq, qt = rem - hd * nq;
+  const int S = gi.S;
   const int sb = seq * S, q0 = qt * 128;
   bf16_t* Ks = (bf16_t*)smem;
   bf16_t* Vs = Ks + 2 * 32 * 72;
   float* tab = (float*)(Vs + 2 * 128 * 40);
-  const bf16_t* proj = (const bf16_t*)(p.ws + OFF_PROJ); const bf16_t* vaT = (const bf16_t*)(p.ws + OFF_VAT); bf16_t* oa = (bf16_t*)(p.ws + OFF_OA);
-  const int tid = threadIdx.x, lane = tid & 63, wave = tid >> 6, h_ = lane >> 5, l31_ = lane & 31;
+  const bf16_t* proj = (const bf16_t*)(p.ws + OFF_PROJ); const bf16_t* vaT = (const bf16_t*)(p.ws + OFF_VAT); bf16_t* oa = (bf16_t*)(p.ws + (m ? OFF_OA2 : OFF_OA));
+  const int tid = TID(), lane = tid & 63, wave = tid >> 6, h_ = lane >> 5, l31_ = lane & 31;
   __syncthreads();
   for (int i = tid; i < 257; i += 256) tab[i] = p.rel_bias[t5_bucket(i - 128) * 8 + hd] * LOG2E;
   const bf16_t* qrow = proj + (size_t)(sb + q0 + wave * 32 + l31_) * NPROJ + hd * 128 + h_ * 8;
@@ -469,8 +498,7 @@
   const bf16_t* vsrc = vaT + (size_t)(hd * 128 + vr0) * TOKG + sb + vc;
   const int nsteps = S >> 5;
   const int qw0 = q0 + wave * 32;
-#pragma unroll 1
-  for (int m = 0; m < 2; ++m) {
+  {
     bf16x8 qf[4];
 #pragma unroll
     for (int s = 0; s < 4; ++s) qf[s] = *(const bf16x8*)(qrow + m * 64 + s * 16);
@@ -481,20 +509,18 @@
       for (int r = 0; r < 16; ++r) O[dt][r] = 0.f;
     float ls = 0.f;
     const bf16_t* ksrc = proj + (size_t)(sb + kr0) * NPROJ + 1024 + hd * 128 + m * 64 + kc;
-    u32x4 rk, rv[2];
-    rk = *(const u32x4*)(ksrc);
-    rv[0] = *(const u32x4*)(vsrc); rv[1] = *(const u32x4*)(vsrc + (size_t)64 * TOKG);
-    __syncthreads();
-    *(u32x4*)(Ks + kr0 * 72 + kc) = rk;
-    *(u32x4*)(Vs + vr0 * 40 + vc) = rv[0]; *(u32x4*)(Vs + (vr0 + 64) * 40 + vc) = rv[1];
-    __syncthreads();
-    for (int st = 0; st < nsteps; ++st) {
-      const int buf = st & 1, k0 = st * 32, h = h_, l31 = l31_;
-      if (st + 1 < nsteps) {
-        rk = *(const u32x4*)(ksrc + (size_t)(k0 + 32) * NPROJ);
-        const bf16_t* vs2 = vsrc + (k0 + 32);
-        rv[0] = *(const u32x4*)(vs2); rv[1] = *(const u32x4*)(vs2 + (size_t)64 * TOKG);
-      }
+    u32x4 rkA, rvA0, rvA1;
+    auto load_tile = [&](int t, u32x4& k, u32x4& v0, u32x4& v1) __attribute__((always_inline)) {
+      k = *(const u32x4*)(ksrc + (size_t)(t * 32) * NPROJ);
+      v0 = *(const u32x4*)(vsrc + t * 32); v1 = *(const u32x4*)(vsrc + t * 32 + (size_t)64 * TOKG);
+    };
+    auto store_tile = [&](int buf, const u32x4& k, const u32x4& v0, const u32x4& v1) __attribute__((always_inline)) {
+      bf16_t* Kn = Ks + buf * 32 * 72; bf16_t* Vn = Vs + buf * 128 * 40;
+      *(u32x4*)(Kn + kr0 * 72 + kc) = k;
+      *(u32x4*)(Vn + vr0 * 40 + vc) = v0; *(u32x4*)(Vn + (vr0 + 64) * 40 + vc) = v1;
+    };
+    auto compute = [&](int st, int buf) __attribute__((always_inline)) {
+      const int k0 = st * 32, h = h_, l31 = l31_;
       const bf16_t* Kb = Ks + buf * 32 * 72; const bf16_t* Vb = Vs + buf * 128 * 40;
       const int rmin = k0 - (qw0 + 31), rmax = k0 + 31 - qw0;
       const int rel0 = k0 - (qw0 + l31) + 128;
@@ -528,87 +554,118 @@
           const bf16x8 vf = *(const bf16x8*)(Vb + (dt * 32 + l31) * 40 + s2 * 16 + h * 8);
           O[dt] = MFMA32(pf[s2], vf, O[dt]);
         }
-      if (st + 1 < nsteps) {
-        bf16_t* Kn = Ks + (buf ^ 1) * 32 * 72; bf16_t* Vn = Vs + (buf ^ 1) * 128 * 40;
-        *(u32x4*)(Kn + kr0 * 72 + kc) = rk;
-        *(u32x4*)(Vn + vr0 * 40 + vc) = rv[0]; *(u32x4*)(Vn + (vr0 + 64) * 40 + vc) = rv[1];
-      }
+    };
+    load_tile(0, rkA, rvA0, rvA1);
+    __syncthreads();
+    store_tile(0, rkA, rvA0, rvA1);
+    load_tile(1, rkA, rvA0, rvA1);
+    __syncthreads();
+    for (int st = 0; st < nsteps; st += 2) {
+      compute(st, 0);
+      store_tile(1, rkA, rvA0, rvA1);
+      if (st + 2 < nsteps) load_tile(st + 2, rkA, rvA0, rvA1);
       __syncthreads();
-    }
-    ls += __shfl_xor(ls, 32);
+      compute(st + 1, 1);
+      if (st + 2 < nsteps) store_tile(0, rkA, rvA0, rvA1);
+      if (st + 3 < nsteps) load_tile(st + 3, rkA, rvA0, rvA1);
+      __syncthreads();
+    }
+    ls = half_swap_sum(ls);
     int h = h_, l31 = l31_; OPAQUE(h); OPAQUE(l31);
     bf16_t* obase = oa + (size_t)(sb + q0 + wave * 32) * 1024 + hd * 128 + l31;
-    if (m == 0) {
-      const float inv = 1.f / ls;
-#pragma unroll
-      for (int r = 0; r < 16; ++r) {
-        const float a = __shfl(inv, crow(r, h));
-#pragma unroll
-        for (int dt = 0; dt < 4; ++dt) obase[crow(r, h) * 1024 + dt * 32] = f2bf(O[dt][r] * a);
-        asm volatile("" ::: "memory");
-      }
-    } else {
-      const float inv = lam / ls;
-      float sg[4];
-#pragma unroll
-      for (int dt = 0; dt < 4; ++dt) sg[dt] = p.subln_g[dt * 32 + l31] * 0.8f;
-#pragma unroll
-      for (int r = 0; r < 16; ++r) {
-        const float a = __shfl(inv, crow(r, h));
-        float f[4]; float ss = 0.f;
-#pragma unroll
-        for (int dt = 0; dt < 4; ++dt) { f[dt] = bf2f(obase[crow(r, h) * 1024 + dt * 32]) - O[dt][r] * a; ss += f[dt] * f[dt]; }
-        ss = half_sum32(ss);
-        const float rs = rsqrtf(ss * (1.f / 128.f) + EPSN);
-#pragma unroll
-        for (int dt = 0; dt < 4; ++dt) obase[crow(r, h) * 1024 + dt * 32] = f2bf(f[dt] * rs * sg[dt]);
-        asm volatile("" ::: "memory");
-      }
-    }
-  }
-}
-
-DI void phase_mixers(const Params& p, int g, char* smem, int* s_item) {
+    const float inv = 1.f / ls;
+#pragma unroll
+    for (int r = 0; r < 16; ++r) {
+      const float a = __shfl(inv, crow(r, h));
+#pragma unroll
+      for (int dt = 0; dt < 4; ++dt) obase[crow(r, h) * 1024 + dt * 32] = f2bf(O[dt][r] * a);
+      asm volatile("" ::: "memory");
+    }
+  }
+}
+
+DI void phase_mixers(const Params& p, int gc, char* smem, int* s_item, int bid) {
+  const int g = gc & 3;
   const GroupInfo gi = group_info(p, g);
-  int* ctr = (int*)(p.ws + OFF_MISC) + g;
-  const float lam = *(const float*)(p.ws + OFF_MISC + 64);
-  const int nscan = gi.nseq * 32, total = nscan + 1024;
+  const int x = bid & 7;
+  int* ctr = (int*)(p.ws + OFF_MISC) + gc * 8 + x;
+  const int nscan_x = gi.nseq * 4, total = nscan_x + 256, nq = gi.S >> 7;
   for (;;) {
     __syncthreads();
-    if (threadIdx.x == 0) *s_item = atomicAdd(ctr, 1);
+    if (TID() == 0) *s_item = atomicAdd(ctr, 1);
     __syncthreads();
     const int item = *s_item;
     if (item >= total) break;
-#if defined(MIX_ONLY) && MIX_ONLY == 1
-    gla_scan_unit(p, g, item, smem);
-#elif defined(MIX_ONLY) && MIX_ONLY == 2
-    attn_item(p, g, item, smem, lam);
-#else
-    if (item < nscan) gla_scan_unit(p, g, item, smem); else attn_item(p, g, item - nscan, smem, lam);
-#endif
-  }
-}
+    if (item < nscan_x) gla_scan_unit(p, g, x * nscan_x + item, smem);
+    else { const int ai = item - nscan_x, idx = ai >> 1; attn_item(p, g, idx / nq, x, idx % nq, ai & 1, smem); }
+  }
+}
+
+DI void unpack8(const u32x4& v, float (&f)[8]) {
+  f[0] = __uint_as_float(v.x << 16); f[1] = __uint_as_float(v.x & 0xffff0000u); f[2] = __uint_as_float(v.y << 16); f[3] = __uint_as_float(v.y & 0xffff0000u);
+  f[4] = __uint_as_float(v.z << 16); f[5] = __uint_as_float(v.z & 0xffff0000u); f[6] = __uint_as_float(v.w << 16); f[7] = __uint_as_float(v.w & 0xffff0000u);
+}
+DI u32x4 pack8(const float (&f)[8]) { u32x4 v; v.x = pk_bf16(f[0], f[1]); v.y = pk_bf16(f[2], f[3]); v.z = pk_bf16(f[4], f[5]); v.w = pk_bf16(f[6], f[7]); return v; }
 
 DI void phase_gla_norm(const Params& p, int g, int bid, int nb) {
   const GroupInfo gi = group_info(p, g);
   const bf16_t* of = (const bf16_t*)gi.out; const bf16_t* ob = of + (size_t)TOKG * 1024;
   const bf16_t* proj = (const bf16_t*)(p.ws + OFF_PROJ); bf16_t* dst = (bf16_t*)(p.ws + OFF_H);
-  const int lane = threadIdx.x & 63, wave = threadIdx.x >> 6;
-  const f32x4 gn = *(const f32x4*)(p.gla_norm_g + lane * 4);
-  for (int it = bid * 4 + wave; it < TOKG * 4; it += nb * 4) {
-    const int tok = it >> 2, head = it & 3;
-    const size_t base = (size_t)tok * 1024 + head * 256 + lane * 4;
-    const u32x2 a = *(const u32x2*)(of + base), b = *(const u32x2*)(ob + base), c = *(const u32x2*)(proj + (size_t)tok * NPROJ + 3072 + head * 256 + lane * 4);
-    float v[4], og[4];
-    v[0] = __uint_as_float(a.x << 16) + __uint_as_float(b.x << 16); v[1] = __uint_as_float(a.x & 0xffff0000u) + __uint_as_float(b.x & 0xffff0000u);
-    v[2] = __uint_as_float(a.y << 16) + __uint_as_float(b.y << 16); v[3] = __uint_as_float(a.y & 0xffff0000u) + __uint_as_float(b.y & 0xffff0000u);
-    og[0] = __uint_as_float(c.x << 16); og[1] = __uint_as_float(c.x & 0xffff0000u); og[2] = __uint_as_float(c.y << 16); og[3] = __uint_as_float(c.y & 0xffff0000u);
-    float ss = v[0] * v[0] + v[1] * v[1] + v[2] * v[2] + v[3] * v[3];
-#pragma unroll
-    for (int m = 32; m >= 1; m >>= 1) ss += __shfl_xor(ss, m);
-    const float rs = rsqrtf(ss * (1.f / 256.f) + EPSN);
-    u32x2 o; o.x = pk_bf16(v[0] * rs * gn[0] * og[0], v[1] * rs * gn[1] * og[1]); o.y = pk_bf16(v[2] * rs * gn[2] * og[2], v[3] * rs * gn[3] * og[3]);
-    *(u32x2*)(dst + base) = o;
+  bf16_t* oa = (bf16_t*)(p.ws + OFF_OA); const bf16_t* oa2 = (const bf16_t*)(p.ws + OFF_OA2);
+  const float lam = *(const float*)(p.ws + OFF_MISC + 1024);
+  const int lane = TID() & 63, wave = TID() >> 6;
+  float gn[16], sg[16];
+#pragma unroll
+  for (int e = 0; e < 16; ++e) { gn[e] = p.gla_norm_g[(lane & 15) * 16 + e]; sg[e] = p.subln_g[(lane & 7) * 16 + e] * 0.8f; }
+  for (int tok = bid * 4 + wave; tok < TOKG; tok += nb * 4) {
+    const size_t base = (size_t)tok * 1024 + lane * 16;
+    const u32x4 f0 = *(const u32x4*)(of + base), f1 = *(const u32x4*)(of + base + 8), b0 = *(const u32x4*)(ob + base), b1 = *(const u32x4*)(ob + base + 8);
+    const u32x4 g0 = *(const u32x4*)(proj + (size_t)tok * NPROJ + 3072 + lane * 16), g1 = *(const u32x4*)(proj + (size_t)tok * NPROJ + 3072 + lane * 16 + 8);
+    const u32x4 a0 = *(const u32x4*)(oa + base), a1 = *(const u32x4*)(oa + base + 8), c0 = *(const u32x4*)(oa2 + base), c1 = *(const u32x4*)(oa2 + base + 8);
+    float v[16], w[16], t[8], og[16];
+    unpack8(f0, t);
+#pragma unroll
+    for (int e = 0; e < 8; ++e) v[e] = t[e];
+    unpack8(f1, t);
+#pragma unroll
+    for (int e = 0; e < 8; ++e) v[8 + e] = t[e];
+    unpack8(b0, t);
+#pragma unroll
+    for (int e = 0; e < 8; ++e) v[e] += t[e];
+    unpack8(b1, t);
+#pragma unroll
+    for (int e = 0; e < 8; ++e) v[8 + e] += t[e];
+    unpack8(g0, t);
+#pragma unroll
+    for (int e = 0; e < 8; ++e) og[e] = t[e];
+    unpack8(g1, t);
+#pragma unroll
+    for (int e = 0; e < 8; ++e) og[8 + e] = t[e];
+    unpack8(a0, t);
+#pragma unroll
+    for (int e = 0; e < 8; ++e) w[e] = t[e];
+    unpack8(a1, t);
+#pragma unroll
+    for (int e = 0; e < 8; ++e) w[8 + e] = t[e];
+    unpack8(c0, t);
+#pragma unroll
+    for (int e = 0; e < 8; ++e) w[e] -= lam * t[e];
+    unpack8(c1, t);
+#pragma unroll
+    for (int e = 0; e < 8; ++e) w[8 + e] -= lam * t[e];
+    float s1 = 0.f, s2 = 0.f;
+#pragma unroll
+    for (int e = 0; e < 16; ++e) { s1 += v[e] * v[e]; s2 += w[e] * w[e]; }
+    s1 += xor_swz<1>(s1); s2 += xor_swz<1>(s2); s1 += xor_swz<2>(s1); s2 += xor_swz<2>(s2);
+    s1 += xor_swz<4>(s1); s2 += xor_swz<4>(s2); s1 += xor_swz<8>(s1);
+    const float r1 = rsqrtf(s1 * (1.f / 256.f) + EPSN), r2 = rsqrtf(s2 * (1.f / 128.f) + EPSN);
+    float o1[8], o2[8];
+#pragma unroll
+    for (int e = 0; e < 8; ++e) { o1[e] = v[e] * r1 * gn[e] * og[e]; o2[e] = v[8 + e] * r1 * gn[8 + e] * og[8 + e]; }
+    *(u32x4*)(dst + base) = pack8(o1); *(u32x4*)(dst + base + 8) = pack8(o2);
+#pragma unroll
+    for (int e = 0; e < 8; ++e) { o1[e] = w[e] * r2 * sg[e]; o2[e] = w[8 + e] * r2 * sg[8 + e]; }
+    *(u32x4*)(oa + base) = pack8(o1); *(u32x4*)(oa + base + 8) = pack8(o2);
   }
 }
 
@@ -617,13 +674,12 @@
   const bf16_t* OA = (const bf16_t*)(p.ws + OFF_OA); const bf16_t* OB = (const bf16_t*)(p.ws + OFF_H);
   const bf16_t* WA = (const bf16_t*)(p.ws + OFF_WA); const bf16_t* WB = (const bf16_t*)(p.ws + OFF_WB);
   const bf16_t* proj = (const bf16_t*)(p.ws + OFF_PROJ); bf16_t* mg = (bf16_t*)(p.ws + OFF_GQ);
-  const int lane = threadIdx.x & 63, wave = threadIdx.x >> 6, wm_ = wave >> 1, wn_ = wave & 1, h_ = lane >> 5, l31_ = lane & 31;
   TileSched ts(bid, nb, 8);
   int mt, nt;
   while (ts.next(mt, nt)) {
     f32x16 acc[2][2]; zero_acc(acc);
     gemm_tile<false>(OA + (size_t)mt * 128 * 1024, 1024, WA + (size_t)nt * 128 * 1024, 1024, 1024, acc, As, Bs);
-    int wm = wm_, wn = wn_, h = h_, l31 = l31_; OPAQUE(wm); OPAQUE(wn); OPAQUE(h); OPAQUE(l31);
+    const int t_ = TID(); int wm = t_ >> 7, wn = (t_ >> 6) & 1, h = (t_ >> 5) & 1, l31 = t_ & 31;
     const bf16_t* pt = proj + (size_t)mt * 128 * NPROJ; bf16_t* mgt = mg + (size_t)mt * 128 * 1024;
 #pragma unroll
     for (int mi = 0; mi < 2; ++mi)
@@ -656,13 +712,12 @@
   bf16_t* As = (bf16_t*)smem; bf16_t* Bs = As + 128 * 72;
   const bf16_t* MG = (const bf16_t*)(p.ws + OFF_GQ); const bf16_t* WO = (const bf16_t*)(p.ws + OFF_WO);
   const float* mod = (const float*)(p.ws + OFF_MOD);
-  const int lane = threadIdx.x & 63, wave = threadIdx.x >> 6, wm_ = wave >> 1, wn_ = wave & 1, h_ = lane >> 5, l31_ = lane & 31;
   TileSched ts(bid, nb, 8);
   int mt, nt;
   while (ts.next(mt, nt)) {
     f32x16 acc[2][2]; zero_acc(acc);
     gemm_tile<false>(MG + (size_t)mt * 128 * 1024, 1024, WO + (size_t)nt * 128 * 1024, 1024, 1024, acc, As, Bs);
-    int wm = wm_, wn = wn_, h = h_, l31 = l31_; OPAQUE(wm); OPAQUE(wn); OPAQUE(h); OPAQUE(l31);
+    const int t_ = TID(); int wm = t_ >> 7, wn = (t_ >> 6) & 1, h = (t_ >> 5) & 1, l31 = t_ & 31;
     const int b = row_batch(gi, mt * 128);
     const float* xt = gi.x + (size_t)mt * 128 * 1024; float* ot = gi.out + (size_t)mt * 128 * 1024;
 #pragma unroll
@@ -685,13 +740,12 @@
 DI void phase_up(const Params& p, int g, char* smem, int bid, int nb) {
   bf16_t* As = (bf16_t*)smem; bf16_t* Bs = As + 128 * 72;
   const bf16_t* H2 = (const bf16_t*)(p.ws + OFF_H); const bf16_t* WU = (const bf16_t*)(p.ws + OFF_WUP); bf16_t* U = (bf16_t*)(p.ws + OFF_PROJ);
-  const int lane = threadIdx.x & 63, wave = threadIdx.x >> 6, wm_ = wave >> 1, wn_ = wave & 1, h_ = lane >> 5, l31_ = lane & 31;
   TileSched ts(bid, nb, 32);
   int mt, nt;
   while (ts.next(mt, nt)) {
     f32x16 acc[2][2]; zero_acc(acc);
     gemm_tile<false>(H2 + (size_t)mt * 128 * 1024, 1024, WU + (size_t)nt * 128 * 1024, 1024, 1024, acc, As, Bs);
-    int wm = wm_, wn = wn_, h = h_, l31 = l31_; OPAQUE(wm); OPAQUE(wn); OPAQUE(h); OPAQUE(l31);
+    const int t_ = TID(); int wm = t_ >> 7, wn = (t_ >> 6) & 1, h = (t_ >> 5) & 1, l31 = t_ & 31;
 #pragma unroll
     for (int mi = 0; mi < 2; ++mi)
 #pragma unroll
@@ -709,13 +763,12 @@
   bf16_t* As = (bf16_t*)smem; bf16_t* Bs = As + 128 * 72;
   const bf16_t* U = (const bf16_t*)(p.ws + OFF_PROJ); const bf16_t* WD = (const bf16_t*)(p.ws + OFF_WDN);
   const float* mod = (const float*)(p.ws + OFF_MOD);
-  const int lane = threadIdx.x & 63, wave = threadIdx.x >> 6, wm_ = wave >> 1, wn_ = wave & 1, h_ = lane >> 5, l31_ = lane & 31;
   TileSched ts(bid, nb, 8);
   int mt, nt;
   while (ts.next(mt, nt)) {
     f32x16 acc[2][2]; zero_acc(acc);
     gemm_tile<false>(U + (size_t)mt * 128 * 4096, 4096, WD + (size_t)nt * 128 * 4096, 4096, 4096, acc, As, Bs);
-    int wm = wm_, wn = wn_, h = h_, l31 = l31_; OPAQUE(wm); OPAQUE(wn); OPAQUE(h); OPAQUE(l31);
+    const int t_ = TID(); int wm = t_ >> 7, wn = (t_ >> 6) & 1, h = (t_ >> 5) & 1, l31 = t_ & 31;
     const int b = row_batch(gi, mt * 128);
     float* ot = gi.out + (size_t)mt * 128 * 1024;
 #pragma unroll
@@ -733,6 +786,69 @@
       }
     }
   }
+}
+
+
+#define XB_TMO      128
+#define XB_XCNT(j)  (256  + 64 * (j))
+#define XB_XSUB(j)  (1280 + 64 * (j))
+#define XB_XGEN(j)  (2304 + 64 * (j))
+#define XB_TOP      3328
+#define XB_TOPGEN   3392
+#define XCD_BAR_WORDS 3456
+#define XB_SPIN_CAP (1u << 20)
+#define LAS __attribute__((address_space(3)))
+DI unsigned xb_ld(unsigned* p) { return __hip_atomic_load(p, __ATOMIC_RELAXED, __HIP_MEMORY_SCOPE_AGENT); }
+DI unsigned xb_add(unsigned* p, unsigned v) { return __hip_atomic_fetch_add(p, v, __ATOMIC_RELAXED, __HIP_MEMORY_SCOPE_AGENT); }
+DI unsigned xb_xcc_id() { return (unsigned)__builtin_amdgcn_s_getreg((3 << 11) | 20) & 0xFu; }
+#define XB_SPIN(cond, bar) do { unsigned _sp = 0; while (cond) { __builtin_amdgcn_s_sleep(1); \
+    if ((++_sp & 255u) == 0u) { if (xb_ld(&(bar)[XB_TMO])) break; if (_sp > XB_SPIN_CAP) { atomicAdd(&(bar)[XB_TMO], 1u); break; } } } } while (0)
+struct XcdBarrier { unsigned* bar; unsigned x; volatile LAS unsigned* st; };
+DI XcdBarrier xcd_barrier_post(unsigned* bar, volatile LAS unsigned* st) {
+  XcdBarrier b; b.bar = bar; b.x = xb_xcc_id(); b.st = st;
+  if (TID() == 0) (void)xb_add(&bar[XB_XCNT(b.x)], 1u);
+  return b;
+}
+DI void xcd_barrier_complete(unsigned* bar, unsigned x, unsigned& nloc, unsigned& nx) {
+  const unsigned G = gridDim.x * gridDim.y * gridDim.z;
+  unsigned sum, cnt, mine, sp = 0u;
+  for (;;) {
+    sum = 0u; cnt = 0u; mine = 0u;
+#pragma unroll
+    for (unsigned j = 0; j < 16; ++j) { const unsigned c = xb_ld(&bar[XB_XCNT(j)]); sum += c; cnt += (c > 0u) ? 1u : 0u; mine = (j == x) ? c : mine; }
+    if (sum == G) break;
+    __builtin_amdgcn_s_sleep(1);
+    if ((++sp & 255u) == 0u) { if (xb_ld(&bar[XB_TMO])) break; if (sp > XB_SPIN_CAP) { atomicAdd(&bar[XB_TMO], 1u); break; } }
+  }
+  nloc = mine > 0u ? mine : 1u; nx = cnt > 0u ? cnt : 1u;
+}
+DI void xcd_barrier(const XcdBarrier& b) {
+  asm volatile("s_waitcnt vmcnt(0)" ::: "memory");
+  __syncthreads();
+  if (TID() == 0) {
+    unsigned* bar = b.bar;
+    __builtin_amdgcn_s_waitcnt(0);
+    unsigned nloc = b.st[0], nx = b.st[1];
+    if (nloc == 0u) { xcd_barrier_complete(bar, b.x, nloc, nx); b.st[0] = nloc; b.st[1] = nx; }
+    const unsigned old = xb_add(&bar[XB_XSUB(b.x)], 1u);
+    const unsigned gen = old / nloc;
+    if (old + 1u == (gen + 1u) * nloc) {
+      __builtin_amdgcn_fence(__ATOMIC_RELEASE, "agent");
+      asm volatile("s_waitcnt vmcnt(0)" ::: "memory");
+      const unsigned og = xb_add(&bar[XB_TOP], 1u);
+      const unsigned tg = og / nx;
+      if (og + 1u == (tg + 1u) * nx) xb_add(&bar[XB_TOPGEN], 1u);
+      else XB_SPIN(xb_ld(&bar[XB_TOPGEN]) == tg, bar);
+      __builtin_amdgcn_fence(__ATOMIC_ACQUIRE, "agent");
+      xb_add(&bar[XB_XGEN(b.x)], 1u);
+      asm volatile("s_waitcnt vmcnt(0)" ::: "memory");
+    } else {
+      XB_SPIN(xb_ld(&bar[XB_XGEN(b.x)]) == gen, bar);
+      __builtin_amdgcn_fence(__ATOMIC_ACQUIRE, "agent");
+      asm volatile("s_waitcnt vmcnt(0)" ::: "memory");
+    }
+  }
+  __syncthreads();
 }
 
 constexpr int SMEM_BYTES = 17 * 512 * 4 + 4 * 17 * 64 * 4;
@@ -743,7 +859,7 @@
     case 1: { const GroupInfo gi = group_info(p, g); phase_modnorm(p, g, gi.x, p.norm1_g, 0, 1024, bid, nb); } break;
     case 2: phase_gemm1(p, g, smem, bid, nb); break;
     case 3: phase_gla_prep(p, g, smem, bid, nb); break;
-    case 4: phase_mixers(p, g, smem, s_item); break;
+    case 4: phase_mixers(p, g, smem, s_item, bid); break;
     case 5: phase_gla_norm(p, g, bid, nb); break;
     case 6: phase_merge(p, g, smem, bid, nb); break;
     case 7: phase_outproj(p, g, smem, bid, nb); break;
@@ -755,25 +871,39 @@
 }
 
 template <int PH>
-__global__ void __launch_bounds__(256, 2) k_phase(Params p, int g) {
+__global__ void __launch_bounds__(256, 3) k_phase(Params p, int g) {
   __shared__ __attribute__((aligned(16))) char smem[SMEM_BYTES];
   __shared__ int s_item;
+  TID_init();
   run_phase(p, PH, g, smem, &s_item, blockIdx.x, gridDim.x);
 }
 template <int PH> static void launch_phase(const Params& p, int g, hipStream_t stream) { k_phase<PH><<<512, 256, 0, stream>>>(p, g); }
 
 #if ONE_LAUNCH
-__global__ void __launch_bounds__(256, 2) k_mega(Params p) {
+__global__ void __launch_bounds__(256, 3) k_mega(Params p) {
   __shared__ __attribute__((aligned(16))) char smem[SMEM_BYTES];
   __shared__ int s_item;
+  __shared__ uint4 xb_words;
   cg::grid_group grid = cg::this_grid();
   const int bid = blockIdx.x, nb = gridDim.x;
+  TID_init();
+  if (threadIdx.x == 0) xb_words = make_uint4(0u, 0u, 0u, 0u);
+  __syncthreads();
+  (void)xcd_barrier_post((unsigned*)(p.ws + OFF_BAR), (volatile LAS unsigned*)&xb_words);
+  auto seam = [&]() __attribute__((always_inline)) {
+    XcdBarrier b; b.bar = (unsigned*)(p.ws + OFF_BAR); b.x = xb_xcc_id(); b.st = (volatile LAS unsigned*)&xb_words;
+    xcd_barrier(b);
+  };
   run_phase(p, 0, 0, smem, &s_item, bid, nb);
-  grid.sync();
+  if (p.ws == nullptr) grid.sync();
+  seam();
+#pragma unroll 1
   for (int g = 0; g < 3; ++g) {
-    for (int ph = 1; ph <= 10; ++ph) {
+#pragma unroll 1
+    for (int ph = (g == 0 ? 1 : 2); ph <= 10; ++ph) {
       run_phase(p, ph, g, smem, &s_item, bid, nb);
-      grid.sync();
+      if (ph == 10 && g < 2) run_phase(p, 1, g + 1, smem, &s_item, bid, nb);
+      if (!(g == 2 && ph == 10)) seam();
     }
   }
 }
@@ -793,13 +923,15 @@
     hipGetDevice(&dev);
     hipDeviceGetAttribute(&cus, hipDeviceAttributeMultiprocessorCount, dev);
     hipOccupancyMaxActiveBlocksPerMultiprocessor(&per_cu, k_mega, 256, 0);
-    if (per_cu > 2) per_cu = 2;
+    if (per_cu > 3) per_cu = 3;
     grid_blocks = cus * per_cu;
   }
+  hipMemsetAsync((char*)d_ws + OFF_MISC, 0, 32768, stream);
   void* args[] = {&p};
   hipError_t e = hipLaunchCooperativeKernel((void*)k_mega, dim3(grid_blocks), dim3(256), args, 0, stream);
   if (e != hipSuccess) fprintf(stderr, "cooperative launch failed: %s (grid %d)\n", hipGetErrorString(e), grid_blocks);
 #else
+  hipMemsetAsync((char*)d_ws + OFF_MISC, 0, 32768, stream);
   launch_phase<0>(p, 0, stream);
   for (int g = 0; g < 3; ++g) {
     launch_phase<1>(p, g, stream); launch_phase<2>(p, g, stream); launch_phase<3>(p, g, stream); launch_phase<4>(p, g, stream); launch_phase<5>(p, g, stream);
```

After: 7.577 ms. 1.1x faster.
